# Kernel optimization log

Hardware: AMD Instinct MI355X
Metric: run time of the kernel (lower is better)

Reference implementation:

```python
"""Two consecutive layers of a hybrid diffusion / flow-matching backbone over latent tokens with an un-noised context prefix.

Inputs:
  x      (BATCH, SEQ, D_MODEL)      noisy latent tokens on a flattened grid (row = t // GRID_W, col = t % GRID_W)
  c      (BATCH, D_MODEL)           per-sample conditioning vector (timestep + pooled condition)
  ctx    (BATCH, CTX_LEN, D_MODEL)  context tokens (prefix of the same trunk, no positions)
  c_ctx  (D_MODEL,)                 learned constant modulation vector for context tokens
  plus all learned parameters (stacked over layers).
Output:
  latent stream (BATCH, SEQ, D_MODEL).

Layer 0 (even): windowed GQA with sink logits (A) || multi-scale pooling (B), then ConvFFN.
Layer 1 (odd) : chunked spatial-gating MLP (C) || 2-D Fourier mixing (D), then ConvFFN.
"""
import jax, jax.numpy as jnp
from jax import lax

D_MODEL = 2048
BATCH = 1
SEQ = 8192
DEPTH = 2

GRID_W = 64
CTX_LEN = 256
MIX_WIDTH = D_MODEL
HEAD_DIM = 128
A_Q_HEADS = (MIX_WIDTH // 2) // HEAD_DIM
A_KV_HEADS = 2
A_GROUP = A_Q_HEADS // A_KV_HEADS
A_Q_DIM = A_Q_HEADS * HEAD_DIM
A_KV_DIM = A_KV_HEADS * HEAD_DIM
WINDOW = 128
BLOCK = 128
ROPE_THETA = 10000.0
AXIS_DIM = HEAD_DIM // 2
ATTN_SCALE = HEAD_DIM ** -0.5
NEG_INF = -1e30
B_GROUPS = 4
B_WIDTH = MIX_WIDTH // 2
B_GROUP_DIM = B_WIDTH // B_GROUPS
POOL_WINDOWS = (2, 4, 8, 16)
AB_IN = A_Q_DIM + 2 * A_KV_DIM + B_WIDTH
C_WIDTH = MIX_WIDTH // 2
C_GROUPS = 4
C_GROUP_DIM = C_WIDTH // C_GROUPS
CHUNK = 128
D_WIDTH = MIX_WIDTH - C_WIDTH
D_GROUPS = 8
D_GROUP_DIM = D_WIDTH // D_GROUPS
CD_IN = 2 * C_WIDTH + D_WIDTH
D_FF = ((8 * D_MODEL // 3 + 255) // 256) * 256
N_EVEN = (DEPTH + 1) // 2
N_ODD = DEPTH // 2
EPS = 1e-6


def _rms(x, g):
    xf = x.astype(jnp.float32)
    y = xf * lax.rsqrt(jnp.mean(xf * xf, axis=-1, keepdims=True) + EPS)
    return (y * g.astype(jnp.float32)).astype(x.dtype)


def _modulate(h, shift, scale):
    return h * (1 + scale) + shift


def _axial_angles(n):
    rows = n // GRID_W
    row = jnp.repeat(jnp.arange(rows, dtype=jnp.float32), GRID_W)
    col = jnp.tile(jnp.arange(GRID_W, dtype=jnp.float32), rows)
    inv = ROPE_THETA ** (-jnp.arange(0, AXIS_DIM, 2, dtype=jnp.float32) / AXIS_DIM)
    return row[:, None] * inv[None, :], col[:, None] * inv[None, :]


def _rope_half(x, ang):
    x1, x2 = jnp.split(x, 2, axis=-1)
    cos = jnp.cos(ang)[:, None, :]
    sin = jnp.sin(ang)[:, None, :]
    return jnp.concatenate([x1 * cos - x2 * sin, x2 * cos + x1 * sin], axis=-1)


def _rope_2d(x, ang_r, ang_c):
    xf = x.astype(jnp.float32)
    xr, xc = jnp.split(xf, 2, axis=-1)
    return jnp.concatenate([_rope_half(xr, ang_r), _rope_half(xc, ang_c)], axis=-1).astype(x.dtype)


def _window_attention(q, k, v, kc, vc, sink):
    B, N = q.shape[0], q.shape[1]
    nb = N // BLOCK
    L = kc.shape[1]
    qb = q.reshape(B, nb, BLOCK, A_KV_HEADS, A_GROUP, HEAD_DIM)

    def band(t):
        tp = jnp.pad(t, ((0, 0), (BLOCK, BLOCK), (0, 0), (0, 0))).reshape(B, nb + 2, BLOCK, A_KV_HEADS, HEAD_DIM)
        return jnp.concatenate([tp[:, :-2], tp[:, 1:-1], tp[:, 2:]], axis=2)

    kw, vw = band(k), band(v)
    qpos = jnp.arange(N).reshape(nb, BLOCK)
    kpos = (jnp.arange(nb)[:, None] - 1) * BLOCK + jnp.arange(3 * BLOCK)[None, :]
    valid = ((jnp.abs(qpos[:, :, None] - kpos[:, None, :]) <= WINDOW)
             & (kpos[:, None, :] >= 0) & (kpos[:, None, :] < N))
    s_band = jnp.einsum('bnqhgd,bnkhd->bnhgqk', qb, kw).astype(jnp.float32) * ATTN_SCALE
    s_band = jnp.where(valid[None, :, None, None], s_band, NEG_INF)
    s_ctx = jnp.einsum('bnqhgd,blhd->bnhgql', qb, kc).astype(jnp.float32) * ATTN_SCALE
    s_sink = jnp.broadcast_to(sink.astype(jnp.float32).reshape(1, 1, A_KV_HEADS, A_GROUP, 1, 1),
                              (B, nb, A_KV_HEADS, A_GROUP, BLOCK, 1))
    pr = jax.nn.softmax(jnp.concatenate([s_band, s_ctx, s_sink], axis=-1), axis=-1).astype(v.dtype)
    o = (jnp.einsum('bnhgqk,bnkhd->bnqhgd', pr[..., :3 * BLOCK], vw)
         + jnp.einsum('bnhgql,blhd->bnqhgd', pr[..., 3 * BLOCK:3 * BLOCK + L], vc))
    return o.reshape(B, N, A_Q_DIM)


def _ctx_attention(q, k, v, sink):
    B, L = q.shape[0], q.shape[1]
    qg = q.reshape(B, L, A_KV_HEADS, A_GROUP, HEAD_DIM)
    s = jnp.einsum('blhgd,bmhd->bhglm', qg, k).astype(jnp.float32) * ATTN_SCALE
    s_sink = jnp.broadcast_to(sink.astype(jnp.float32).reshape(1, A_KV_HEADS, A_GROUP, 1, 1),
                              (B, A_KV_HEADS, A_GROUP, L, 1))
    pr = jax.nn.softmax(jnp.concatenate([s, s_sink], axis=-1), axis=-1)[..., :L].astype(v.dtype)
    o = jnp.einsum('bhglm,bmhd->blhgd', pr, v)
    return o.reshape(B, L, A_Q_DIM)


def _pool_mix(z, w_pool, pool_scale):
    B, N = z.shape[0], z.shape[1]
    zf = z.astype(jnp.float32)
    cs = jnp.concatenate([jnp.zeros((B, 1, B_WIDTH), jnp.float32), jnp.cumsum(zf, axis=1)], axis=1)
    cs = cs.reshape(B, N + 1, B_GROUPS, B_GROUP_DIM)
    t = jnp.arange(N)
    half = jnp.array(POOL_WINDOWS, dtype=jnp.int32) // 2
    lo = jnp.clip(t[:, None] - half[None, :], 0, N)
    hi = jnp.clip(t[:, None] + half[None, :], 0, N)
    gidx = jnp.arange(B_GROUPS)[None, :]
    mean = (cs[:, hi, gidx] - cs[:, lo, gidx]) / (hi - lo).astype(jnp.float32)[None, :, :, None]
    d = (mean - zf.reshape(B, N, B_GROUPS, B_GROUP_DIM)).astype(z.dtype)
    y = jnp.einsum('bngc,gcd->bngd', d, w_pool).reshape(B, N, B_WIDTH)
    return y * pool_scale


def _even_mix(h, hc, ang_r, ang_c, w_in, qn_g, kn_g, sink, w_pool, pool_scale, w_out, need_ctx):
    B, N = h.shape[0], h.shape[1]
    L = hc.shape[1]
    p = h @ w_in
    q = _rms(p[..., :A_Q_DIM].reshape(B, N, A_Q_HEADS, HEAD_DIM), qn_g)
    k = _rms(p[..., A_Q_DIM:A_Q_DIM + A_KV_DIM].reshape(B, N, A_KV_HEADS, HEAD_DIM), kn_g)
    v = p[..., A_Q_DIM + A_KV_DIM:A_Q_DIM + 2 * A_KV_DIM].reshape(B, N, A_KV_HEADS, HEAD_DIM)
    q = _rope_2d(q, ang_r, ang_c)
    k = _rope_2d(k, ang_r, ang_c)
    pkv = hc @ w_in[:, A_Q_DIM:A_Q_DIM + 2 * A_KV_DIM]
    kc = _rms(pkv[..., :A_KV_DIM].reshape(B, L, A_KV_HEADS, HEAD_DIM), kn_g)
    vc = pkv[..., A_KV_DIM:].reshape(B, L, A_KV_HEADS, HEAD_DIM)
    y = jnp.concatenate([_window_attention(q, k, v, kc, vc, sink),
                         _pool_mix(p[..., A_Q_DIM + 2 * A_KV_DIM:], w_pool, pool_scale)], axis=-1) @ w_out
    if not need_ctx:
        return y, None
    qc = _rms((hc @ w_in[:, :A_Q_DIM]).reshape(B, L, A_Q_HEADS, HEAD_DIM), qn_g)
    yc = jnp.concatenate([_ctx_attention(qc, kc, vc, sink),
                          _pool_mix(hc @ w_in[:, A_Q_DIM + 2 * A_KV_DIM:], w_pool, pool_scale)], axis=-1) @ w_out
    return y, yc


def _fourier_mix(f, w_fourier):
    B, N = f.shape[0], f.shape[1]
    fg = f.astype(jnp.float32).reshape(B, N, D_GROUPS, D_GROUP_DIM)
    z = jnp.fft.fftn(fg, axes=(1, 3), norm='ortho').real.astype(f.dtype)
    return z.reshape(B, N, D_WIDTH) @ w_fourier


def _odd_mix(h, w_in, v_norm_g, w_spatial, b_spatial, w_fourier, w_out):
    B, N = h.shape[0], h.shape[1]
    nc = N // CHUNK
    p = h @ w_in
    u = jax.nn.gelu(p[..., :C_WIDTH], approximate=False)
    v = _rms(jax.nn.gelu(p[..., C_WIDTH:2 * C_WIDTH], approximate=False), v_norm_g)
    vc = v.reshape(B, nc, CHUNK, C_GROUPS, C_GROUP_DIM)
    s = jnp.einsum('gpq,bkqgc->bkpgc', w_spatial, vc) + b_spatial.T[:, :, None]
    c_out = u * s.reshape(B, N, C_WIDTH)
    d_out = _fourier_mix(p[..., 2 * C_WIDTH:], w_fourier)
    return jnp.concatenate([c_out, d_out], axis=-1) @ w_out


def _dwconv3(u, w, b):
    up = jnp.pad(u, ((0, 0), (1, 1), (0, 0)))
    return up[:, :-2] * w[0] + up[:, 1:-1] * w[1] + up[:, 2:] * w[2] + b


def _conv_ffn(h, w_up, conv_w, conv_b, w_down):
    u = _dwconv3(h @ w_up, conv_w, conv_b)
    g, val = jnp.split(u, 2, axis=-1)
    return (jax.nn.silu(g) * val) @ w_down


def setup_inputs(seed: int = 0) -> dict:
    key = jax.random.key(seed)
    ks = iter(jax.random.split(key, 32))

    def nrm(shape, scale):
        return jax.random.normal(next(ks), shape, jnp.float32) * scale

    def gain(shape):
        return 1.0 + nrm(shape, 0.02)

    return {
        'x': nrm((BATCH, SEQ, D_MODEL), 1.0),
        'c': nrm((BATCH, D_MODEL), 1.0),
        'ctx': nrm((BATCH, CTX_LEN, D_MODEL), 1.0),
        'c_ctx': nrm((D_MODEL,), 1.0),
        'w_mod': nrm((DEPTH, D_MODEL, 6 * D_MODEL), D_MODEL ** -0.5),
        'b_mod': nrm((DEPTH, 6 * D_MODEL), 0.02),
        'norm1_g': gain((DEPTH, D_MODEL)),
        'norm2_g': gain((DEPTH, D_MODEL)),
        'ab_w_in': nrm((N_EVEN, D_MODEL, AB_IN), D_MODEL ** -0.5),
        'a_q_norm_g': gain((N_EVEN, HEAD_DIM)),
        'a_k_norm_g': gain((N_EVEN, HEAD_DIM)),
        'a_sink': nrm((N_EVEN, A_Q_HEADS), 0.5),
        'b_w_pool': nrm((N_EVEN, B_GROUPS, B_GROUP_DIM, B_GROUP_DIM), B_GROUP_DIM ** -0.5),
        'b_pool_scale': gain((N_EVEN, B_WIDTH)),
        'ab_w_out': nrm((N_EVEN, MIX_WIDTH, D_MODEL), MIX_WIDTH ** -0.5),
        'cd_w_in': nrm((N_ODD, D_MODEL, CD_IN), D_MODEL ** -0.5),
        'c_v_norm_g': gain((N_ODD, C_WIDTH)),
        'c_w_spatial': nrm((N_ODD, C_GROUPS, CHUNK, CHUNK), CHUNK ** -0.5),
        'c_b_spatial': gain((N_ODD, C_GROUPS, CHUNK)),
        'd_w_fourier': nrm((N_ODD, D_WIDTH, D_WIDTH), D_WIDTH ** -0.5),
        'cd_w_out': nrm((N_ODD, MIX_WIDTH, D_MODEL), MIX_WIDTH ** -0.5),
        'f_w_up': nrm((DEPTH, D_MODEL, 2 * D_FF), D_MODEL ** -0.5),
        'f_conv_w': nrm((DEPTH, 3, 2 * D_FF), 3 ** -0.5),
        'f_conv_b': nrm((DEPTH, 2 * D_FF), 0.02),
        'f_w_down': nrm((DEPTH, D_FF, D_MODEL), D_FF ** -0.5),
    }


def reference(x, c, ctx, c_ctx, w_mod, b_mod, norm1_g, norm2_g, ab_w_in, a_q_norm_g, a_k_norm_g, a_sink,
              b_w_pool, b_pool_scale, ab_w_out, cd_w_in, c_v_norm_g, c_w_spatial, c_b_spatial, d_w_fourier,
              cd_w_out, f_w_up, f_conv_w, f_conv_b, f_w_down):
    ang_r, ang_c = _axial_angles(x.shape[1])
    for layer in range(DEPTH):
        need_ctx = layer < DEPTH - 1
        is_even = layer % 2 == 0
        i = layer // 2
        mod = jax.nn.silu(c) @ w_mod[layer] + b_mod[layer]
        ml = jnp.split(mod[:, None, :], 6, axis=-1)
        mod_c = jax.nn.silu(c_ctx) @ w_mod[layer] + b_mod[layer]
        mc = jnp.split(mod_c[None, None, :], 6, axis=-1)
        h = _modulate(_rms(x, norm1_g[layer]), ml[0], ml[1])
        if is_even:
            hc = _modulate(_rms(ctx, norm1_g[layer]), mc[0], mc[1])
            y, yc = _even_mix(h, hc, ang_r, ang_c, ab_w_in[i], a_q_norm_g[i], a_k_norm_g[i], a_sink[i],
                              b_w_pool[i], b_pool_scale[i], ab_w_out[i], need_ctx)
        else:
            y = _odd_mix(h, cd_w_in[i], c_v_norm_g[i], c_w_spatial[i], c_b_spatial[i], d_w_fourier[i], cd_w_out[i])
            if need_ctx:
                hc = _modulate(_rms(ctx, norm1_g[layer]), mc[0], mc[1])
                yc = _odd_mix(hc, cd_w_in[i], c_v_norm_g[i], c_w_spatial[i], c_b_spatial[i], d_w_fourier[i], cd_w_out[i])
        x = x + ml[2] * y
        x = x + ml[5] * _conv_ffn(_modulate(_rms(x, norm2_g[layer]), ml[3], ml[4]),
                                  f_w_up[layer], f_conv_w[layer], f_conv_b[layer], f_w_down[layer])
        if need_ctx:
            ctx = ctx + mc[2] * yc
            ctx = ctx + mc[5] * _conv_ffn(_modulate(_rms(ctx, norm2_g[layer]), mc[3], mc[4]),
                                          f_w_up[layer], f_conv_w[layer], f_conv_b[layer], f_w_down[layer])
    return x
```

## Files before the change

kernel.hip:

```cpp
#include <hip/hip_runtime.h>
#include <hip/hip_cooperative_groups.h>
#include <cstdio>
#include <cstdint>
namespace cg = cooperative_groups;

#define LAS __attribute__((address_space(3)))
typedef unsigned short bf16_t;
typedef short bf16x8 __attribute__((ext_vector_type(8)));
typedef short s16x4 __attribute__((ext_vector_type(4)));
typedef float f32x4 __attribute__((ext_vector_type(4)));
typedef float f32x2 __attribute__((ext_vector_type(2)));
typedef unsigned u32x4 __attribute__((ext_vector_type(4)));
typedef unsigned u32x2 __attribute__((ext_vector_type(2)));

constexpr int NT = 8192, DM = 2048, LC = 256, MR = NT + LC;
constexpr int FF = 5632, FF2 = 11264;
constexpr float EPS = 1e-6f;
constexpr size_t MiB = 1u << 20;
constexpr size_t WS_CTL = 0, CTL_BYTES = 1 * MiB;
constexpr size_t WS_W_IN0 = 2 * MiB, WS_W_OUT0X = 12 * MiB, WS_W_OB0 = 20 * MiB, WS_W_POOL = 24 * MiB, WS_W_IN1 = 25 * MiB,
                 WS_W_OUT1X = 37 * MiB, WS_W_OB1 = 49 * MiB, WS_W_FO = 53 * MiB, WS_W_UP0 = 55 * MiB, WS_W_UP1 = 99 * MiB,
                 WS_W_DN0 = 143 * MiB, WS_W_DN1 = 165 * MiB, WS_W_SPBD = 187 * MiB, WS_W_CHD = 188 * MiB,
                 WS_W_A1 = 188 * MiB + 65536, WS_W_A2 = 188 * MiB + 262144, WS_TW = 188 * MiB + 524288;
constexpr size_t WS_H = 190 * MiB, WS_QB = 223 * MiB, WS_KB = 239 * MiB, WS_VT = 244 * MiB, WS_ZB = 249 * MiB, WS_CAT = 265 * MiB,
                 WS_U = 313 * MiB, WS_ACT = 489 * MiB, WS_YP = 313 * MiB  ,
                 WS_U1 = 577 * MiB, WS_GV = 593 * MiB, WS_PF = 609 * MiB, WS_VTN = 625 * MiB, WS_GT2 = 641 * MiB, WS_END = 673 * MiB;

enum { PH_PREP = 0, PH_NORM_A0, PH_G_IN0, PH_QKPOOL, PH_ATTN, PH_G_OUT0, PH_NORM_B0, PH_G_UP0, PH_CONV0, PH_G_DN0,
       PH_NORM_A1, PH_G_IN1, PH_G_F1, PH_G_S1, PH_G_S2, PH_G_OUT1, PH_NORM_B1, PH_G_UP1, PH_CONV1, PH_G_DN1, PH_COUNT };

constexpr int PH_REP[20] = {1, 1, 1, 1, 1, 1, 1, 1, 1, 1, 1, 1, 1, 1, 1, 1, 1, 1, 1, 1};
struct Args { const float* in[25]; float* out; unsigned char* ws; int ph_lo, ph_hi; };

struct Ctx {
    const __attribute__((address_space(4))) Args* ap; float* out; unsigned char* ws;
    int tid, lane, wave, G, bid, rep;
};
#define FIN(i) (F.ap->in[i])

__device__ __forceinline__ unsigned cvt_pk_bf16(float lo, float hi) { unsigned r; asm volatile("v_cvt_pk_bf16_f32 %0, %1, %2" : "=v"(r) : "v"(lo), "v"(hi)); return r; }
__device__ __forceinline__ float bf2f(bf16_t b) { return __uint_as_float(((unsigned)b) << 16); }
__device__ __forceinline__ float bflo(unsigned w) { return __uint_as_float(w << 16); }
__device__ __forceinline__ float bfhi(unsigned w) { return __uint_as_float(w & 0xffff0000u); }
__device__ __forceinline__ bf16_t f2bf(float f) { return (bf16_t)(cvt_pk_bf16(f, 0.f) & 0xffffu); }
__device__ __forceinline__ float wave_sum(float v) {
#pragma unroll
    for (int o = 1; o < 64; o <<= 1) v += __shfl_xor(v, o);
    return v;
}
__device__ __forceinline__ f32x2 gelu_pk(f32x2 v) {
    const f32x2 av = __builtin_elementwise_abs(v), d = av * 0.2316418882f + 1.0f;
    f32x2 t; t.x = __builtin_amdgcn_rcpf(d.x); t.y = __builtin_amdgcn_rcpf(d.y);
    f32x2 q = t * 0.5307027145f + (-0.7265760135f); q = q * t + 0.7107068705f; q = q * t + (-0.142248368f); q = q * t + 0.127414796f; q = q * t;
    const f32x2 s = (v * v) * (-0.72134752044f);
    f32x2 e; e.x = __builtin_amdgcn_exp2f(s.x); e.y = __builtin_amdgcn_exp2f(s.y);
    const f32x2 m = v * (q * e), r = v - m;
    f32x2 o; o.x = v.x < 0.f ? m.x : r.x; o.y = v.y < 0.f ? m.y : r.y; return o;
}

constexpr int BM = 256, BK = 64, HALF = 128, HTB = HALF * BK * 2, STAGE_BYTES = 8 * HTB, NXCD = 8, WGM = 8;
__device__ __forceinline__ int lds_byte(int r, int c) { const int st = (r >> 4) * 2 + (c >> 5), rr = r & 15, cc = c & 31, ob = rr * 64 + cc * 2; return st * 1024 + (ob ^ (((ob >> 9) & 1) << 5)); }
__device__ __forceinline__ void stage_rc(int b, int& R, int& C) { const int st = b / 1024, sb = b % 1024, swz = sb ^ (((sb >> 9) & 1) << 5); R = (st >> 1) * 16 + swz / 64; C = (st & 1) * 32 + (swz % 64) / 2; }
__device__ __forceinline__ int perm32(int rho) { const int n = rho >> 4, i = rho & 15; return 8 * (i >> 2) + 4 * n + (i & 3); }

struct GU { const char* A; const char* B; unsigned lda2, ldb2; int nt; int perm; unsigned hA, hB; };
enum { EK_BF16 = 0, EK_RES = 1, EK_GATE = 2, EK_TW = 3, EK_Z2 = 4 };
struct EP { int kind; bf16_t* O; unsigned ldc; unsigned hoff; int gelu; unsigned dup; unsigned choff; const float* base; float* outf; const float* vec; const bf16_t* U1p; const float* bias; };

__device__ __forceinline__ void tile_order(int L, int nM, int nN, int& pm, int& pn) {
    const int nwg = nM * nN; int wgid = L;
    { const int q = nwg / NXCD, r = nwg % NXCD, xcd = wgid % NXCD, off = wgid / NXCD; wgid = (xcd < r ? xcd * (q + 1) : r * (q + 1) + (xcd - r) * q) + off; }
    const int nig = WGM * nN, gid = wgid / nig, fm = gid * WGM, gsz = (nM - fm) < WGM ? (nM - fm) : WGM;
    pm = fm + ((wgid % nig) % gsz); pn = (wgid % nig) / gsz;
}

__device__ __forceinline__ int gemm_units(int ph) {
    switch (ph) {
        case PH_G_IN0: return 386;
        case PH_G_OUT0: return 256;
        case PH_G_UP0: case PH_G_UP1: return 32 * 44;
        case PH_G_DN0: case PH_G_DN1: return 256;
        case PH_G_IN1: return 384;
        case PH_G_F1: return 256;
        case PH_G_S1: return 256;
        case PH_G_S2: return 256;
        case PH_G_OUT1: return 256;
    }
    return 0;
}

__device__ __forceinline__ void unit_desc(const Ctx& F, int ph, int L, GU& u, EP& e) {
    unsigned char* ws = F.ws;
    e.kind = EK_BF16; e.O = nullptr; e.ldc = 0; e.hoff = 0; e.gelu = 0; e.dup = 0; e.choff = 128; u.hA = 0; u.hB = 0; e.base = nullptr; e.outf = nullptr; e.vec = nullptr; e.U1p = nullptr; e.bias = nullptr;
    u.perm = 1;
    const bf16_t* H = (const bf16_t*)(ws + WS_H);
    switch (ph) {
    case PH_G_IN0: {
        const bf16_t* W = (const bf16_t*)(ws + WS_W_IN0);
        u.lda2 = DM * 2; u.ldb2 = DM * 2; u.nt = DM / BK;
        if (L < 322) {
            int pm, pn;
            if (L < 320) tile_order(L, 32, 10, pm, pn); else { pm = 32; pn = 4 + (L - 320); }
            if (pn == 5) {
                u.A = (const char*)(W + (size_t)1280 * DM); u.B = (const char*)(H + (size_t)pm * 256 * DM);
                e.O = (bf16_t*)(ws + WS_VT) + pm * 256; e.ldc = MR;
            } else {
                u.A = (const char*)(H + (size_t)pm * 256 * DM); u.B = (const char*)(W + (size_t)pn * 256 * DM);
                if (pn < 4) { e.O = (bf16_t*)(ws + WS_QB) + (size_t)pm * 256 * 1024 + pn * 256; e.ldc = 1024; }
                else if (pn == 4) { e.O = (bf16_t*)(ws + WS_KB) + (size_t)pm * 256 * 256; e.ldc = 256; }
                else { e.O = (bf16_t*)(ws + WS_ZB) + (size_t)pm * 256 * 1024 + (pn - 6) * 256; e.ldc = 1024; }
            }
        } else if (L < 354) {
            const int f = L - 322, mo = f >> 2, g = f & 3;
            u.A = (const char*)((const bf16_t*)(ws + WS_W_OB0) + (size_t)mo * 256 * 1024 + g * 256); u.lda2 = 1024 * 2;
            u.B = (const char*)((const bf16_t*)(ws + WS_W_POOL) + (size_t)g * 65536); u.ldb2 = 256 * 2; u.nt = 4;
            e.O = (bf16_t*)(ws + WS_W_OUT0X) + (size_t)mo * 256 * 2048 + 1024 + g * 256; e.ldc = 2048;
        } else {
            const int f = L - 354, mo = f >> 2, ct = f & 3;
            u.A = (const char*)((const bf16_t*)(ws + WS_W_OB1) + (size_t)mo * 256 * 1024); u.lda2 = 1024 * 2;
            u.B = (const char*)((const bf16_t*)(ws + WS_W_FO) + (size_t)ct * 256 * 1024); u.ldb2 = 1024 * 2; u.nt = 16;
            e.O = (bf16_t*)(ws + WS_W_OUT1X) + (size_t)mo * 256 * 2048 + 1024 + ct * 256; e.ldc = 2048;
        }
        e.hoff = 128u * e.ldc;
    } break;
    case PH_G_OUT0: case PH_G_OUT1: {
        int pm, pn; tile_order(L, 32, 8, pm, pn);
        const int l1 = (ph == PH_G_OUT1); const int kd = 2048;
        u.A = (const char*)((const bf16_t*)(ws + WS_CAT) + (size_t)pm * 256 * kd); u.lda2 = kd * 2;
        u.B = (const char*)((const bf16_t*)(ws + (l1 ? WS_W_OUT1X : WS_W_OUT0X)) + (size_t)pn * 256 * kd); u.ldb2 = kd * 2; u.nt = kd / BK; u.perm = 0;
        e.kind = EK_RES; e.base = (l1 ? (const float*)F.out : FIN(0)) + (size_t)pm * 256 * DM + pn * 256; e.outf = F.out + (size_t)pm * 256 * DM + pn * 256;
        e.vec = (const float*)(ws + WS_CTL) + l1 * 12288 + 2 * DM + pn * 256;
    } break;
    case PH_G_UP0: case PH_G_UP1: {
        int pm, pn; tile_order(L, 32, 44, pm, pn);
        u.A = (const char*)(H + (size_t)pm * 256 * DM); u.lda2 = DM * 2;
        u.B = (const char*)((const bf16_t*)(ws + (ph == PH_G_UP1 ? WS_W_UP1 : WS_W_UP0)) + (size_t)pn * 256 * DM); u.ldb2 = DM * 2; u.nt = DM / BK;
        e.O = (bf16_t*)(ws + WS_U) + (size_t)pm * 256 * FF2 + pn * 256; e.ldc = FF2; e.hoff = 128u * FF2;
    } break;
    case PH_G_DN0: case PH_G_DN1: {
        int pm, pn; tile_order(L, 32, 8, pm, pn);
        const int l1 = (ph == PH_G_DN1);
        u.A = (const char*)((const bf16_t*)(ws + WS_ACT) + (size_t)pm * 256 * FF); u.lda2 = FF * 2;
        u.B = (const char*)((const bf16_t*)(ws + (l1 ? WS_W_DN1 : WS_W_DN0)) + (size_t)pn * 256 * FF); u.ldb2 = FF * 2; u.nt = FF / BK; u.perm = 0;
        e.kind = EK_RES; e.base = F.out + (size_t)pm * 256 * DM + pn * 256; e.outf = F.out + (size_t)pm * 256 * DM + pn * 256;
        e.vec = (const float*)(ws + WS_CTL) + l1 * 12288 + 5 * DM + pn * 256;
    } break;
    case PH_G_IN1: {
        int pm, pn; tile_order(L, 32, 12, pm, pn);
        u.A = (const char*)(H + (size_t)pm * 256 * DM); u.lda2 = DM * 2;
        u.B = (const char*)((const bf16_t*)(ws + WS_W_IN1) + (size_t)pn * 256 * DM); u.ldb2 = DM * 2; u.nt = DM / BK;
        const size_t dst = pn < 4 ? WS_U1 : (pn < 8 ? WS_GV : WS_PF);
        e.O = (bf16_t*)(ws + dst) + (size_t)pm * 256 * 1024 + (pn & 3) * 256; e.ldc = 1024; e.hoff = 128u * 1024; e.gelu = pn < 8;
    } break;
    case PH_G_F1: {
        const int tt = L >> 3, g = L & 7, a0 = 2 * tt;
        u.A = (const char*)(ws + WS_W_CHD); u.lda2 = 128 * 2;
        u.B = (const char*)((const bf16_t*)(ws + WS_PF) + (size_t)a0 * 1024 + g * 128); u.ldb2 = 64 * 1024 * 2; u.hB = 1024 * 2; u.nt = 2;
        e.O = (bf16_t*)(ws + WS_GT2) + (size_t)g * 128 * 16384 + a0 * 256; e.ldc = 16384; e.hoff = 128; e.choff = 256;
    } break;
    case PH_G_S1: {
        u.A = (const char*)(ws + WS_W_A1); u.lda2 = 256 * 2;
        u.B = (const char*)((const bf16_t*)(ws + WS_GT2) + (size_t)L * 256 * 256); u.ldb2 = 256 * 2; u.nt = 4;
        e.kind = EK_TW; e.O = (bf16_t*)(ws + WS_YP) + (size_t)(L * 4) * 16384; e.bias = (const float*)(ws + WS_TW);
    } break;
    case PH_G_S2: {
        if (L < 128) {
            const int dq = L >> 2, ct = L & 3;
            u.A = (const char*)(ws + WS_W_A2); u.lda2 = 512 * 2;
            u.B = (const char*)((const bf16_t*)(ws + WS_YP) + (size_t)ct * 256 * 16384 + dq * 512); u.ldb2 = 16384 * 2; u.nt = 8;
            e.kind = EK_Z2; e.O = (bf16_t*)(ws + WS_CAT) + (size_t)(4 * dq) * 2048 + 1024 + ct * 256; e.ldc = 2048;
        } else {
            const int f = L - 128, kp = f >> 2, g = f & 3;
            u.A = (const char*)((const bf16_t*)(ws + WS_W_SPBD) + (size_t)g * 65536); u.lda2 = 256 * 2;
            u.B = (const char*)((const bf16_t*)(ws + WS_VTN) + (size_t)g * 256 * 8192 + kp * 256); u.ldb2 = 8192 * 2; u.nt = 4;
            e.kind = EK_GATE; e.O = (bf16_t*)(ws + WS_CAT) + (size_t)kp * 256 * 2048 + g * 256; e.ldc = 2048; e.hoff = 128u * 2048;
            e.U1p = (const bf16_t*)(ws + WS_U1) + (size_t)kp * 256 * 1024 + g * 256; e.bias = FIN(18) + g * 128;
        }
    } break;
    default: u.A = nullptr; u.B = nullptr; u.lda2 = 0; u.ldb2 = 0; u.nt = 2; break;
    }
    if (u.hA == 0) u.hA = 128u * u.lda2;
    if (u.hB == 0) u.hB = 128u * u.ldb2;
}

constexpr size_t WS_TAB = 1 * MiB;
__device__ __forceinline__ int tab_off(int ph) {
    switch (ph) {
        case PH_G_IN0: return 0; case PH_G_OUT0: return 386; case PH_G_UP0: return 642; case PH_G_DN0: return 2050; case PH_G_IN1: return 2306;
        case PH_G_F1: return 2690; case PH_G_S1: return 2946; case PH_G_S2: return 3202; case PH_G_OUT1: return 3458; case PH_G_UP1: return 3714; case PH_G_DN1: return 5122;
    }
    return 0;
}
constexpr int TAB_UNITS = 5378;
__device__ __forceinline__ void store_rec(unsigned long long* r, const GU& u, const EP& e) {
    r[0] = (unsigned long long)u.A; r[1] = (unsigned long long)u.B; r[2] = (unsigned long long)u.lda2 | ((unsigned long long)u.ldb2 << 32);
    r[3] = (unsigned long long)(unsigned)u.nt | ((unsigned long long)(unsigned)u.perm << 32);
    r[4] = (unsigned long long)(unsigned)e.kind | ((unsigned long long)(unsigned)e.gelu << 32);
    r[5] = e.kind == EK_RES ? (unsigned long long)e.outf : (unsigned long long)e.O;
    r[6] = (unsigned long long)e.ldc | ((unsigned long long)e.hoff << 32);
    r[7] = (unsigned long long)e.dup | ((unsigned long long)e.choff << 32);
    r[10] = (unsigned long long)u.hA | ((unsigned long long)u.hB << 32);
    r[8] = e.kind == EK_RES ? (unsigned long long)e.base : (unsigned long long)e.U1p;
    r[9] = e.kind == EK_RES ? (unsigned long long)e.vec : (unsigned long long)e.bias;
}
__device__ __forceinline__ unsigned ldu(const unsigned* p) { return (unsigned)__builtin_amdgcn_readfirstlane((int)__hip_atomic_load(p, __ATOMIC_RELAXED, __HIP_MEMORY_SCOPE_AGENT)); }
__device__ __forceinline__ unsigned long long ldu64(const unsigned* p) { return (unsigned long long)ldu(p) | ((unsigned long long)ldu(p + 1) << 32); }
__device__ __forceinline__ void load_gu(const unsigned* r, GU& u) {
    u.A = (const char*)ldu64(r); u.B = (const char*)ldu64(r + 2); u.lda2 = ldu(r + 4); u.ldb2 = ldu(r + 5); u.nt = (int)ldu(r + 6); u.perm = (int)ldu(r + 7); u.hA = ldu(r + 20); u.hB = ldu(r + 21);
}
__device__ __forceinline__ void load_ep(const unsigned* r, EP& e) {
    e.kind = (int)ldu(r + 8); e.gelu = (int)ldu(r + 9);
    const unsigned long long p5 = ldu64(r + 10); e.O = (bf16_t*)p5; e.outf = (float*)p5;
    e.ldc = ldu(r + 12); e.hoff = ldu(r + 13); e.dup = ldu(r + 14); e.choff = ldu(r + 15);
    const unsigned long long p8 = ldu64(r + 16), p9 = ldu64(r + 18);
    e.base = (const float*)p8; e.U1p = (const bf16_t*)p8; e.vec = (const float*)p9; e.bias = (const float*)p9;
}

__device__ __forceinline__ bool kind_ok(int ph, int kind) {
    const bool res = (ph == PH_G_OUT0) | (ph == PH_G_OUT1) | (ph == PH_G_DN0) | (ph == PH_G_DN1);
    if (kind == EK_RES) return res;
    if (kind == EK_GATE || kind == EK_Z2) return ph == PH_G_S2;
    if (kind == EK_TW) return ph == PH_G_S1;
    return !res && ph != PH_G_S1 && ph != PH_G_S2;
}
__device__ __forceinline__ void run_epilogue(const Ctx& F, int ph, const EP& e, const f32x4 (&acc)[2][2][4][2], int wr, int wc, int fr, int fq) {
    asm volatile("" : "+v"(fr), "+v"(fq));
    if (kind_ok(ph, EK_BF16)) {
        const unsigned col0 = wc * 32 + 8 * fq;
#pragma unroll
        for (int ai = 0; ai < 2; ++ai)
#pragma unroll
            for (int m = 0; m < 4; ++m) {
                bf16_t* rowp = e.O + (size_t)ai * e.hoff + (size_t)(wr * 64 + m * 16 + fr) * e.ldc + col0;
#pragma unroll
                for (int bj = 0; bj < 2; ++bj) {
                    f32x4 v0 = acc[ai][bj][m][0], v1 = acc[ai][bj][m][1];
                    if (e.gelu) { f32x2 a = gelu_pk((f32x2){v0[0], v0[1]}), b = gelu_pk((f32x2){v0[2], v0[3]}), c = gelu_pk((f32x2){v1[0], v1[1]}), d = gelu_pk((f32x2){v1[2], v1[3]});
                        v0 = (f32x4){a.x, a.y, b.x, b.y}; v1 = (f32x4){c.x, c.y, d.x, d.y}; }
                    u32x4 w; w.x = cvt_pk_bf16(v0[0], v0[1]); w.y = cvt_pk_bf16(v0[2], v0[3]); w.z = cvt_pk_bf16(v1[0], v1[1]); w.w = cvt_pk_bf16(v1[2], v1[3]);
                    *(u32x4*)(rowp + (size_t)bj * e.choff) = w;
                    if (e.dup) *(u32x4*)(rowp + (size_t)bj * e.choff + e.dup) = w;
                }
            }
    } else if (kind_ok(ph, EK_RES)) {
        const int col0 = wc * 32 + 4 * fq;
#pragma unroll
        for (int bj = 0; bj < 2; ++bj)
#pragma unroll
            for (int n = 0; n < 2; ++n) {
                f32x4 bs[2][4];
                const f32x4 mv = *(const f32x4*)(e.vec + col0 + bj * HALF + n * 16);
#pragma unroll
                for (int ai = 0; ai < 2; ++ai)
#pragma unroll
                    for (int m = 0; m < 4; ++m) bs[ai][m] = *(const f32x4*)(e.base + (size_t)(ai * HALF + wr * 64 + m * 16 + fr) * DM + col0 + bj * HALF + n * 16);
                asm volatile("" ::: "memory");
#pragma unroll
                for (int ai = 0; ai < 2; ++ai)
#pragma unroll
                    for (int m = 0; m < 4; ++m) {
                        const size_t off = (size_t)(ai * HALF + wr * 64 + m * 16 + fr) * DM + col0 + bj * HALF + n * 16;
                        float* dst = e.outf;
                        if (PH_REP[ph] > 1 && F.rep + 1 < PH_REP[ph]) dst = (float*)(F.ws + WS_U) + (e.outf - F.out);
                        *(f32x4*)(dst + off) = bs[ai][m] + mv * acc[ai][bj][m][n];
                    }
                asm volatile("" ::: "memory");
            }
    } else if (kind_ok(ph, EK_GATE) && e.kind == EK_GATE) {
        const unsigned col0 = wc * 32 + 8 * fq;
#pragma unroll
        for (int ai = 0; ai < 2; ++ai) {
            u32x4 uu[4][2]; float bsv[4];
#pragma unroll
            for (int m = 0; m < 4; ++m) {
                const int r = wr * 64 + m * 16 + fr;
                bsv[m] = e.bias[r];
                const bf16_t* up = e.U1p + (size_t)(ai * HALF + r) * 1024 + col0;
                uu[m][0] = *(const u32x4*)up; uu[m][1] = *(const u32x4*)(up + HALF);
            }
            asm volatile("" ::: "memory");
#pragma unroll
            for (int m = 0; m < 4; ++m) {
                const int r = wr * 64 + m * 16 + fr;
                bf16_t* rowp = e.O + (size_t)ai * e.hoff + (size_t)r * e.ldc + col0;
#pragma unroll
                for (int bj = 0; bj < 2; ++bj) {
                    const u32x4 u4 = uu[m][bj];
                    const f32x4 v0 = acc[ai][bj][m][0] + bsv[m], v1 = acc[ai][bj][m][1] + bsv[m];
                    u32x4 w;
                    w.x = cvt_pk_bf16(bflo(u4.x) * v0[0], bfhi(u4.x) * v0[1]); w.y = cvt_pk_bf16(bflo(u4.y) * v0[2], bfhi(u4.y) * v0[3]);
                    w.z = cvt_pk_bf16(bflo(u4.z) * v1[0], bfhi(u4.z) * v1[1]); w.w = cvt_pk_bf16(bflo(u4.w) * v1[2], bfhi(u4.w) * v1[3]);
                    *(u32x4*)(rowp + bj * HALF) = w;
                }
            }
            asm volatile("" ::: "memory");
        }
    } else if (kind_ok(ph, EK_Z2) && e.kind == EK_Z2) {
        const unsigned col0 = wc * 32 + 8 * fq;
#pragma unroll
        for (int ai = 0; ai < 2; ++ai)
#pragma unroll
            for (int m = 0; m < 4; ++m) {
                bf16_t* rowp = e.O + (size_t)((m * 16 + fr) * 128 + 2 * ai + wr) * e.ldc + col0;
#pragma unroll
                for (int bj = 0; bj < 2; ++bj) {
                    const f32x4 v0 = acc[ai][bj][m][0], v1 = acc[ai][bj][m][1];
                    u32x4 w; w.x = cvt_pk_bf16(v0[0], v0[1]); w.y = cvt_pk_bf16(v0[2], v0[3]); w.z = cvt_pk_bf16(v1[0], v1[1]); w.w = cvt_pk_bf16(v1[2], v1[3]);
                    *(u32x4*)(rowp + bj * HALF) = w;
                }
            }
    } else if (kind_ok(ph, EK_TW)) {
        const int a0 = 32 * (wc & 1) + 8 * fq;
        const float* twc = e.bias; const float* tws = e.bias + 8192;
#pragma unroll
        for (int m = 0; m < 4; ++m) {
            const int d = wr * 64 + m * 16 + fr;
            const f32x4 c0 = *(const f32x4*)(twc + d * 64 + a0), c1 = *(const f32x4*)(twc + d * 64 + a0 + 4);
            const f32x4 s0 = *(const f32x4*)(tws + d * 64 + a0), s1 = *(const f32x4*)(tws + d * 64 + a0 + 4);
#pragma unroll
            for (int bj = 0; bj < 2; ++bj) {
                const f32x4 r0 = acc[0][bj][m][0], r1 = acc[0][bj][m][1], i0 = acc[1][bj][m][0], i1 = acc[1][bj][m][1];
                const f32x4 yr0 = r0 * c0 + i0 * s0, yr1 = r1 * c1 + i1 * s1, yi0 = i0 * c0 - r0 * s0, yi1 = i1 * c1 - r1 * s1;
                bf16_t* p = e.O + (size_t)(2 * bj + (wc >> 1)) * 16384 + d * 128 + a0;
                u32x4 w; w.x = cvt_pk_bf16(yr0[0], yr0[1]); w.y = cvt_pk_bf16(yr0[2], yr0[3]); w.z = cvt_pk_bf16(yr1[0], yr1[1]); w.w = cvt_pk_bf16(yr1[2], yr1[3]);
                *(u32x4*)p = w;
                w.x = cvt_pk_bf16(yi0[0], yi0[1]); w.y = cvt_pk_bf16(yi0[2], yi0[3]); w.z = cvt_pk_bf16(yi1[0], yi1[1]); w.w = cvt_pk_bf16(yi1[2], yi1[3]);
                *(u32x4*)(p + 64) = w;
            }
        }
    }
}

__device__ __forceinline__ void filler_items(const Ctx& F, LAS unsigned char* lds, int ph, int first_idle);
__device__ __forceinline__ void gemm_phase(const Ctx& F, LAS unsigned char* lds, int ph) {
    const int tid = F.tid, wid = F.wave, lane = F.lane, wr = wid >> 2, wc = wid & 3, fr = lane & 15, fq = lane >> 4;
    const int nunits = gemm_units(ph);
    int Rr, Cc; stage_rc(tid * 16, Rr, Cc);
    const unsigned Ra = (unsigned)Rr, Rp = (unsigned)((Rr & ~31) + perm32(Rr & 31)), C2 = (unsigned)Cc * 2u;
    const unsigned ldsw = (unsigned)wid * 1024u;
    const int aoff = lds_byte(wr * 64 + fr, fq * 8), boff = lds_byte(wc * 32 + fr, fq * 8);
#define PG8_SA(b, h) (((b) * 2 + (h)) * HTB)
#define PG8_SB(b, h) ((4 + (b) * 2 + (h)) * HTB)
#define PG8_STAGE(bufoff, gbase, Rv, ld2) do { const unsigned _vo = (Rv) * (ld2) + C2; const char* _g = (gbase); \
        __builtin_amdgcn_global_load_lds((const unsigned*)(_g + _vo), (LAS unsigned*)(lds + (bufoff) + ldsw), 16, 0, 0); \
        __builtin_amdgcn_global_load_lds((const unsigned*)(_g + (size_t)64 * (ld2) + _vo), (LAS unsigned*)(lds + (bufoff) + ldsw + 8192), 16, 0, 0); } while (0)
#define PG8_LDA(dst, b, h) do { _Pragma("unroll") for (int m = 0; m < 4; ++m) _Pragma("unroll") for (int k = 0; k < 2; ++k) dst[m][k] = *(const LAS bf16x8*)(lds + PG8_SA(b, h) + aoff + m * 2048 + k * 1024); } while (0)
#define PG8_LDB(dst, b, h) do { _Pragma("unroll") for (int n = 0; n < 2; ++n) _Pragma("unroll") for (int k = 0; k < 2; ++k) dst[n][k] = *(const LAS bf16x8*)(lds + PG8_SB(b, h) + boff + n * 2048 + k * 1024); } while (0)
#define PG8_MMA(ai, bj, At, Bt) do { __builtin_amdgcn_s_setprio(1); _Pragma("unroll") for (int m = 0; m < 4; ++m) _Pragma("unroll") for (int n = 0; n < 2; ++n) _Pragma("unroll") for (int k = 0; k < 2; ++k) \
        acc[ai][bj][m][n] = __builtin_amdgcn_mfma_f32_16x16x32_bf16(Bt[n][k], At[m][k], acc[ai][bj][m][n], 0, 0, 0); __builtin_amdgcn_s_setprio(0); } while (0)
#define PG8_WAIT_V(n) asm volatile("s_waitcnt vmcnt(" #n ")" ::: "memory")
#define PG8_WAIT_L(n) asm volatile("s_waitcnt lgkmcnt(" #n ")" ::: "memory")
#define PG8_BAR __builtin_amdgcn_s_barrier()
#define PG8_SCHED __builtin_amdgcn_sched_barrier(0)
    int L = F.bid;
    if (L >= nunits) return;
    const unsigned* tab = (const unsigned*)(F.ws + WS_TAB) + (size_t)tab_off(ph) * 32;
    GU cur;
    load_gu(tab + (size_t)L * 32, cur);
    f32x4 acc[2][2][4][2];
#pragma unroll
    for (int a = 0; a < 2; ++a)
#pragma unroll
        for (int b = 0; b < 2; ++b)
#pragma unroll
            for (int m = 0; m < 4; ++m)
#pragma unroll
                for (int n = 0; n < 2; ++n) acc[a][b][m][n] = (f32x4){0.f, 0.f, 0.f, 0.f};
    bf16x8 At[4][2], B0[2][2], B1[2][2];
    const size_t kstep = (size_t)(BK * 2);
    {
        const unsigned Rb = cur.perm ? Rp : Ra; const size_t hA = cur.hA, hB = cur.hB;
        PG8_STAGE(PG8_SB(0, 0), cur.B, Rb, cur.ldb2); PG8_STAGE(PG8_SB(0, 1), cur.B + hB, Rb, cur.ldb2); PG8_STAGE(PG8_SA(0, 0), cur.A, Ra, cur.lda2); PG8_STAGE(PG8_SA(0, 1), cur.A + hA, Ra, cur.lda2);
        if (wr == 1) PG8_BAR;
        PG8_WAIT_V(2); PG8_BAR;
        PG8_STAGE(PG8_SB(1, 0), cur.B + kstep, Rb, cur.ldb2); PG8_STAGE(PG8_SA(1, 0), cur.A + kstep, Ra, cur.lda2); PG8_STAGE(PG8_SB(1, 1), cur.B + hB + kstep, Rb, cur.ldb2);
        PG8_WAIT_V(6); PG8_BAR;
    }
    for (;;) {
        const int Ln = L + F.G; const bool has_next = Ln < nunits;
        const char* cA = cur.A; const char* cB = cur.B; const int nt = cur.nt;
        const size_t hAc = cur.hA;
        for (int t = 0; t < nt; t += 2) {
            const bool last = (t == nt - 2);
            const char* a1 = cA + (size_t)(t + 1) * kstep;
            const char* a2 = cA + (size_t)(t + 2) * kstep; const char* b2 = cB + (size_t)(t + 2) * kstep;
            unsigned la2 = cur.lda2, lb2 = cur.ldb2; int pm2 = cur.perm; size_t hA2 = cur.hA, hB2 = cur.hB;
            if (last) { GU n2 = cur; if (has_next) load_gu(tab + (size_t)Ln * 32, n2); a2 = n2.A; b2 = n2.B; la2 = n2.lda2; lb2 = n2.ldb2; pm2 = n2.perm; hA2 = n2.hA; hB2 = n2.hB; }
            const unsigned Rb2 = pm2 ? Rp : Ra;
            const char* a3 = a2 + kstep; const char* b3 = b2 + kstep;
            PG8_LDB(B0, 0, 0); PG8_LDB(B1, 0, 1); PG8_SCHED; PG8_LDA(At, 0, 0); PG8_STAGE(PG8_SA(1, 1), a1 + hAc, Ra, cur.lda2);
            PG8_WAIT_V(8); PG8_WAIT_L(0); PG8_BAR; PG8_MMA(0, 0, At, B0); PG8_MMA(0, 1, At, B1); PG8_BAR; PG8_SCHED;
            PG8_LDA(At, 0, 1); PG8_STAGE(PG8_SB(0, 0), b2, Rb2, lb2); PG8_STAGE(PG8_SB(0, 1), b2 + hB2, Rb2, lb2); PG8_STAGE(PG8_SA(0, 0), a2, Ra, la2);
            PG8_WAIT_V(8); PG8_WAIT_L(0); PG8_BAR; PG8_MMA(1, 0, At, B0); PG8_MMA(1, 1, At, B1); PG8_BAR; PG8_SCHED;
            PG8_LDB(B0, 1, 0); PG8_LDB(B1, 1, 1); PG8_SCHED; PG8_LDA(At, 1, 0); PG8_STAGE(PG8_SA(0, 1), a2 + hA2, Ra, la2);
            PG8_WAIT_V(8); PG8_WAIT_L(0); PG8_BAR; PG8_MMA(0, 0, At, B0); PG8_MMA(0, 1, At, B1); PG8_BAR; PG8_SCHED;
            PG8_LDA(At, 1, 1); PG8_STAGE(PG8_SB(1, 0), b3, Rb2, lb2); PG8_STAGE(PG8_SB(1, 1), b3 + hB2, Rb2, lb2); PG8_STAGE(PG8_SA(1, 0), a3, Ra, la2);
            PG8_WAIT_V(8); PG8_WAIT_L(0); PG8_BAR; PG8_MMA(1, 0, At, B0); PG8_MMA(1, 1, At, B1); PG8_BAR; PG8_SCHED;
        }
        if (wr == 0) PG8_BAR;
        { EP ce; load_ep(tab + (size_t)L * 32, ce); run_epilogue(F, ph, ce, acc, wr, wc, fr, fq); }
        if (!has_next) break;
#pragma unroll
        for (int a = 0; a < 2; ++a)
#pragma unroll
            for (int b = 0; b < 2; ++b)
#pragma unroll
                for (int m = 0; m < 4; ++m)
#pragma unroll
                    for (int n = 0; n < 2; ++n) acc[a][b][m][n] = (f32x4){0.f, 0.f, 0.f, 0.f};
        L = Ln; load_gu(tab + (size_t)L * 32, cur);
        if (wr == 1) PG8_BAR;
    }
    PG8_WAIT_V(0);
    PG8_BAR;
    if (ph == PH_G_IN0 && F.bid >= 130) filler_items(F, lds, ph, 130);
    if ((ph == PH_G_UP0 || ph == PH_G_IN1) && F.bid >= 128) filler_items(F, lds, ph, 128);
#undef PG8_SA
#undef PG8_SB
#undef PG8_STAGE
#undef PG8_LDA
#undef PG8_LDB
#undef PG8_MMA
#undef PG8_WAIT_V
#undef PG8_WAIT_L
#undef PG8_BAR
#undef PG8_SCHED
}

constexpr int TR_SCR = 64 * 65 * 4;
struct TJ { const float* W; int ldw; bf16_t* WT; int ldt; int k0, n0; };
__device__ __forceinline__ TJ tr_decode(const Ctx& F, int list, int it) {
    unsigned char* ws = F.ws; TJ j; int nblk;
    constexpr int IUP = 32 * 176, IDN = 88 * 32, IIN1 = 32 * 48, UP1A = 1792;
    if (list == 0) {
        constexpr int I0 = 32 * 40, I1 = 16 * 32;
        if (it < I0) { j.W = FIN(8); j.ldw = 2560; nblk = 40; j.WT = (bf16_t*)(ws + WS_W_IN0); j.ldt = 2048; }
        else if ((it -= I0) < I1) { j.W = FIN(14); j.ldw = 2048; nblk = 32; j.WT = (bf16_t*)(ws + WS_W_OUT0X); j.ldt = 2048; }
        else if ((it -= I1) < I1) { j.W = FIN(14) + (size_t)1024 * 2048; j.ldw = 2048; nblk = 32; j.WT = (bf16_t*)(ws + WS_W_OB0); j.ldt = 1024; }
        else if ((it -= I1) < I1) { j.W = FIN(20); j.ldw = 2048; nblk = 32; j.WT = (bf16_t*)(ws + WS_W_OUT1X); j.ldt = 2048; }
        else { it -= I1; j.W = FIN(20) + (size_t)1024 * 2048; j.ldw = 2048; nblk = 32; j.WT = (bf16_t*)(ws + WS_W_OB1); j.ldt = 1024; }
    } else if (list == 1) { j.W = FIN(21); j.ldw = FF2; nblk = 176; j.WT = (bf16_t*)(ws + WS_W_UP0); j.ldt = 2048; }
    else if (list == 2) {
        if (it < IDN) { j.W = FIN(24); j.ldw = 2048; nblk = 32; j.WT = (bf16_t*)(ws + WS_W_DN0); j.ldt = FF; }
        else if ((it -= IDN) < IIN1) { j.W = FIN(15); j.ldw = 3072; nblk = 48; j.WT = (bf16_t*)(ws + WS_W_IN1); j.ldt = 2048; }
        else { it -= IIN1; j.W = FIN(21) + (size_t)DM * FF2; j.ldw = FF2; nblk = 176; j.WT = (bf16_t*)(ws + WS_W_UP1); j.ldt = 2048; }
    } else {
        if (it < IUP - UP1A) { it += UP1A; j.W = FIN(21) + (size_t)DM * FF2; j.ldw = FF2; nblk = 176; j.WT = (bf16_t*)(ws + WS_W_UP1); j.ldt = 2048; }
        else { it -= IUP - UP1A; j.W = FIN(24) + (size_t)FF * DM; j.ldw = 2048; nblk = 32; j.WT = (bf16_t*)(ws + WS_W_DN1); j.ldt = FF; }
    }
    j.k0 = 64 * (it / nblk); j.n0 = 64 * (it % nblk);
    return j;
}
__device__ __forceinline__ int tr_count(int list) {
    constexpr int IUP = 32 * 176, IDN = 88 * 32, IIN1 = 32 * 48, UP1A = 1792;
    return list == 0 ? 32 * 40 + 4 * 16 * 32 : list == 1 ? IUP : list == 2 ? IDN + IIN1 + UP1A : (IUP - UP1A) + IDN;
}
__device__ __forceinline__ void tr_load(const TJ& j, f32x4 (&v)[16], int lane) {
    const int kl = lane >> 4, nl = (lane & 15) * 4;
#pragma unroll
    for (int i = 0; i < 16; ++i) v[i] = __builtin_nontemporal_load((const f32x4*)(j.W + (size_t)(j.k0 + i * 4 + kl) * j.ldw + j.n0 + nl));
}
__device__ __forceinline__ void tr_store(const TJ& j, const f32x4 (&v)[16], LAS float* scr, int lane) {
    const int kl = lane >> 4, nl = (lane & 15) * 4;
#pragma unroll
    for (int i = 0; i < 16; ++i) { LAS float* d = scr + (i * 4 + kl) * 65 + nl; d[0] = v[i][0]; d[1] = v[i][1]; d[2] = v[i][2]; d[3] = v[i][3]; }
    asm volatile("s_waitcnt lgkmcnt(0)" ::: "memory");
    const int c = lane & 7;
#pragma unroll
    for (int q = 0; q < 8; ++q) { const int n = (lane >> 3) + 8 * q; const LAS float* sp = scr + (8 * c) * 65 + n;
        u32x4 o; o.x = cvt_pk_bf16(sp[0 * 65], sp[1 * 65]); o.y = cvt_pk_bf16(sp[2 * 65], sp[3 * 65]); o.z = cvt_pk_bf16(sp[4 * 65], sp[5 * 65]); o.w = cvt_pk_bf16(sp[6 * 65], sp[7 * 65]);
        *(u32x4*)(j.WT + (size_t)(j.n0 + n) * j.ldt + j.k0 + 8 * c) = o; }
    asm volatile("s_waitcnt lgkmcnt(0)" ::: "memory");
}
__device__ __forceinline__ void tr_run(const Ctx& F, LAS unsigned char* lds, int list, int first, int stride) {
    LAS float* scr = (LAS float*)(lds + F.wave * TR_SCR);
    const int total = tr_count(list);
    int it = first; if (it >= total) return;
    TJ j = tr_decode(F, list, it); f32x4 v[16]; tr_load(j, v, F.lane);
    for (;;) {
        const int itn = it + stride; const bool more = itn < total;
        TJ jn = j; f32x4 vn[16];
        if (more) { jn = tr_decode(F, list, itn); tr_load(jn, vn, F.lane); }
        tr_store(j, v, scr, F.lane);
        if (!more) break;
        j = jn; it = itn;
#pragma unroll
        for (int i = 0; i < 16; ++i) v[i] = vn[i];
    }
}

__device__ __forceinline__ void filler_items(const Ctx& F, LAS unsigned char* lds, int ph, int first_idle) {
    tr_run(F, lds, ph == PH_G_IN0 ? 1 : (ph == PH_G_UP0 ? 2 : 3), (F.bid - first_idle) * 8 + F.wave, (F.G - first_idle) * 8);
    __syncthreads();
}

__device__ __forceinline__ void phase_prep(const Ctx& F, LAS unsigned char* lds) {
    unsigned char* ws = F.ws;
    const int gw = F.bid * 8 + F.wave, NGW = F.G * 8;
    tr_run(F, lds, 0, gw, NGW);
    {
        const int gt = F.bid * 512 + F.tid, NGT = F.G * 512;
        bf16_t* wfo = (bf16_t*)(ws + WS_W_FO);
        for (int i = gt; i < 1024 * 1024 / 4; i += NGT) { const f32x4 v = *(const f32x4*)(FIN(19) + (size_t)i * 4); u32x2 o; o.x = cvt_pk_bf16(v[0], v[1]); o.y = cvt_pk_bf16(v[2], v[3]); *(u32x2*)(wfo + (size_t)i * 4) = o; }
        bf16_t* wpl = (bf16_t*)(ws + WS_W_POOL);
        for (int i = gt; i < 4 * 65536 / 4; i += NGT) { const int e0 = i * 4, g = e0 >> 16, co = e0 & 255; const f32x4 v = *(const f32x4*)(FIN(12) + e0); const f32x4 s = *(const f32x4*)(FIN(13) + g * 256 + co);
            u32x2 o; o.x = cvt_pk_bf16(v[0] * s[0], v[1] * s[1]); o.y = cvt_pk_bf16(v[2] * s[2], v[3] * s[3]); *(u32x2*)(wpl + e0) = o; }
        bf16_t* wsp = (bf16_t*)(ws + WS_W_SPBD);
        for (int i = gt; i < 4 * 65536; i += NGT) { const int g = i >> 16, p = (i >> 8) & 255, q = i & 255;
            const float v = ((p >> 7) == (q >> 7)) ? FIN(17)[g * 16384 + (p & 127) * 128 + (q & 127)] : 0.f; wsp[i] = f2bf(v); }
        bf16_t* a1 = (bf16_t*)(ws + WS_W_A1);
        for (int i = gt; i < 256 * 256; i += NGT) { const int r = i >> 8, k = i & 255, pp = r >> 7, d = r & 127, p = k >> 7, b = k & 127; const float x = (float)((b * d) & 127) * (1.0f / 64.0f);
            const float v = (pp == p ? cospif(x) : (pp == 0 ? sinpif(x) : -sinpif(x))) * 0.08838834764831845f; a1[i] = f2bf(v); }
        bf16_t* a2 = (bf16_t*)(ws + WS_W_A2);
        for (int i = gt; i < 256 * 512; i += NGT) { const int r = i >> 9, k = i & 511, dj = r >> 6, c = r & 63, dk = k >> 7, pp = (k >> 6) & 1, a = k & 63; const float x = (float)((a * c) & 63) * (1.0f / 32.0f);
            const float v = dj == dk ? (pp ? sinpif(x) : cospif(x)) * 0.125f : 0.f; a2[i] = f2bf(v); }
        float* tw = (float*)(ws + WS_TW);
        for (int i = gt; i < 8192; i += NGT) { const int d = i >> 6, a = i & 63; const float x = (float)(a * d) * (1.0f / 4096.0f); tw[i] = cospif(x); tw[8192 + i] = sinpif(x); }
        bf16_t* chd = (bf16_t*)(ws + WS_W_CHD);
        for (int i = gt; i < 256 * 128; i += NGT) { const int n = i >> 7, j = i & 127, part = n >> 7, m = n & 127; const float x = (float)((m * j) & 127) * (1.0f / 64.0f);
            const float v = (part == 0 ? cospif(x) : -sinpif(x)) * 0.08838834764831845f; chd[i] = f2bf(v); }
    }
    {
        const int gt = F.bid * 512 + F.tid, NGT = F.G * 512;
        for (int i = gt; i < TAB_UNITS; i += NGT) {
            int ph = PH_G_DN1;
            if (i < 386) ph = PH_G_IN0; else if (i < 642) ph = PH_G_OUT0; else if (i < 2050) ph = PH_G_UP0; else if (i < 2306) ph = PH_G_DN0; else if (i < 2690) ph = PH_G_IN1;
            else if (i < 2946) ph = PH_G_F1; else if (i < 3202) ph = PH_G_S1; else if (i < 3458) ph = PH_G_S2; else if (i < 3714) ph = PH_G_OUT1; else if (i < 5122) ph = PH_G_UP1;
            GU u; EP e; unit_desc(F, ph, i - tab_off(ph), u, e);
            store_rec((unsigned long long*)(ws + WS_TAB) + (size_t)i * 16, u, e);
        }
    }
}

__device__ __forceinline__ void phase_gemv(const Ctx& F, LAS unsigned char* lds) {
    float* mod = (float*)(F.ws + WS_CTL); float* modc = mod + 2 * 12288;
    LAS f32x2* red = (LAS f32x2*)lds;
    LAS float* sl = (LAS float*)(lds + 16384);
    if (F.bid < 192) {
        for (int i = F.tid; i < 4096; i += 512) { const float v = i < 2048 ? FIN(1)[i] : FIN(3)[i - 2048]; sl[i] = v / (1.f + __expf(-v)); }
        __syncthreads();
    }
    for (int it = F.bid; it < 192; it += F.G) {
        const int l = it / 96, cb = it % 96; const bool dc = (l == 0) && (cb * 128 < 4096);
        const int n0 = cb * 128 + F.lane * 2, k0 = F.wave * 256;
        const float* wp = FIN(4) + ((size_t)l * DM + k0) * 12288 + n0;
        f32x2 a = {0.f, 0.f}, ac = {0.f, 0.f};
        for (int kb = 0; kb < 256; kb += 32) {
            f32x2 w[32];
#pragma unroll
            for (int k = 0; k < 32; ++k) w[k] = __builtin_nontemporal_load((const f32x2*)(wp + (size_t)(kb + k) * 12288));
#pragma unroll
            for (int k = 0; k < 32; ++k) { a += w[k] * sl[k0 + kb + k]; if (dc) ac += w[k] * sl[2048 + k0 + kb + k]; }
        }
        __syncthreads();
        red[(F.wave * 64 + F.lane) * 2] = a; red[(F.wave * 64 + F.lane) * 2 + 1] = ac;
        __syncthreads();
        if (F.tid < 64) {
            f32x2 sa = *(const f32x2*)(FIN(5) + l * 12288 + n0), sc = sa;
#pragma unroll
            for (int w8 = 0; w8 < 8; ++w8) { sa += red[(w8 * 64 + F.lane) * 2]; sc += red[(w8 * 64 + F.lane) * 2 + 1]; }
            *(f32x2*)(mod + l * 12288 + n0) = sa;
            if (dc) *(f32x2*)(modc + n0) = sc;
        }
    }
    __syncthreads();
}

__device__ __forceinline__ void norm_rows(const Ctx& F, const float* X, const float* Xc, int nrows, const float* g, const float* shift, const float* scale, const float* shiftc, const float* scalec, bf16_t* Hout) {
    const int gw = F.bid * 8 + F.wave, NGW = F.G * 8;
    for (int row0 = gw; row0 < nrows; row0 += 2 * NGW) {
        f32x4 v[2][8]; float ss[2];
#pragma unroll
        for (int h = 0; h < 2; ++h) {
            const int row = row0 + h * NGW;
            if (row < nrows) {
                const bool isc = row >= NT;
                const f32x4* xr = (const f32x4*)(isc ? Xc + (size_t)(row - NT) * DM : X + (size_t)row * DM) + F.lane;
#pragma unroll
                for (int j = 0; j < 8; ++j) v[h][j] = xr[64 * j];
            } else {
#pragma unroll
                for (int j = 0; j < 8; ++j) v[h][j] = (f32x4){0.f, 0.f, 0.f, 0.f};
            }
        }
#pragma unroll
        for (int h = 0; h < 2; ++h) { float s = 0.f;
#pragma unroll
            for (int j = 0; j < 8; ++j) s += (v[h][j][0] * v[h][j][0] + v[h][j][1] * v[h][j][1]) + (v[h][j][2] * v[h][j][2] + v[h][j][3] * v[h][j][3]);
            ss[h] = wave_sum(s); }
#pragma unroll
        for (int h = 0; h < 2; ++h) {
            const int row = row0 + h * NGW;
            if (row < nrows) {
                const bool isc = row >= NT;
                const float* shp = isc ? shiftc : shift; const float* scp = isc ? scalec : scale;
                const float rstd = 1.0f / sqrtf(ss[h] * (1.0f / DM) + EPS);
#pragma unroll
                for (int j = 0; j < 8; ++j) {
                    const int col = 4 * F.lane + 256 * j;
                    const f32x4 g4 = *(const f32x4*)(g + col), sh = *(const f32x4*)(shp + col), sc = *(const f32x4*)(scp + col);
                    const f32x4 o = (v[h][j] * rstd) * g4 * (sc + 1.0f) + sh;
                    u32x2 w; w.x = cvt_pk_bf16(o[0], o[1]); w.y = cvt_pk_bf16(o[2], o[3]);
                    *(u32x2*)(Hout + (size_t)row * DM + col) = w;
                }
            }
        }
    }
}

template <int HW> __device__ __forceinline__ void pool_item(const bf16_t* ZB, bf16_t* CAT, int t0, int c0) {
    constexpr int NR = 8 + 2 * HW;
    u32x4 rows[NR];
#pragma unroll
    for (int r = 0; r < NR; ++r) { const int tok = t0 - HW + r; rows[r] = (tok >= 0 && tok < NT) ? *(const u32x4*)(ZB + (size_t)tok * 1024 + c0) : (u32x4){0u, 0u, 0u, 0u}; }
    float s[8] = {0.f, 0.f, 0.f, 0.f, 0.f, 0.f, 0.f, 0.f};
#pragma unroll
    for (int r = 0; r < 2 * HW; ++r) { const u32x4 z = rows[r];
        s[0] += bflo(z.x); s[1] += bfhi(z.x); s[2] += bflo(z.y); s[3] += bfhi(z.y); s[4] += bflo(z.z); s[5] += bfhi(z.z); s[6] += bflo(z.w); s[7] += bfhi(z.w); }
#pragma unroll
    for (int j = 0; j < 8; ++j) {
        const int t = t0 + j; const int lo = t - HW < 0 ? 0 : t - HW, hi = t + HW > NT ? NT : t + HW;
        const float rc = 1.0f / (float)(hi - lo);
        const u32x4 z = rows[HW + j];
        u32x4 o; o.x = cvt_pk_bf16(s[0] * rc - bflo(z.x), s[1] * rc - bfhi(z.x)); o.y = cvt_pk_bf16(s[2] * rc - bflo(z.y), s[3] * rc - bfhi(z.y));
        o.z = cvt_pk_bf16(s[4] * rc - bflo(z.z), s[5] * rc - bfhi(z.z)); o.w = cvt_pk_bf16(s[6] * rc - bflo(z.w), s[7] * rc - bfhi(z.w));
        *(u32x4*)(CAT + (size_t)t * 2048 + 1024 + c0) = o;
        if (j < 7) { const u32x4 zo = rows[j], zn = rows[j + 2 * HW];
            s[0] += bflo(zn.x) - bflo(zo.x); s[1] += bfhi(zn.x) - bfhi(zo.x); s[2] += bflo(zn.y) - bflo(zo.y); s[3] += bfhi(zn.y) - bfhi(zo.y);
            s[4] += bflo(zn.z) - bflo(zo.z); s[5] += bfhi(zn.z) - bfhi(zo.z); s[6] += bflo(zn.w) - bflo(zo.w); s[7] += bfhi(zn.w) - bfhi(zo.w); }
    }
}
__device__ __forceinline__ float row16_sum(float v) {
    v += __shfl_xor(v, 1); v += __shfl_xor(v, 2); v += __shfl_xor(v, 4); v += __shfl_xor(v, 8); return v;
}
__device__ __forceinline__ void phase_qkpool(const Ctx& F) {
    unsigned char* ws = F.ws;
    const int gw = F.bid * 8 + F.wave, NGW = F.G * 8;
    bf16_t* QB = (bf16_t*)(ws + WS_QB); bf16_t* KB = (bf16_t*)(ws + WS_KB);
    const int hs = F.lane >> 4, li = F.lane & 15, half = li >> 3, i0 = 4 * (li & 7), e1 = half * 64 + i0;
    float inv[4], gq1[4], gq2[4], gk1[4], gk2[4];
#pragma unroll
    for (int j = 0; j < 4; ++j) { inv[j] = exp2f(-(float)(i0 + j) * (13.287712379549449f / 32.0f)); gq1[j] = FIN(9)[e1 + j]; gq2[j] = FIN(9)[e1 + 32 + j]; gk1[j] = FIN(10)[e1 + j]; gk2[j] = FIN(10)[e1 + 32 + j]; }
    for (int row = gw; row < MR; row += NGW) {
        const bool isctx = row >= NT;
        float cs[4], sn[4];
        const float pos = isctx ? 0.f : (float)(half == 0 ? (row >> 6) : (row & 63));
#pragma unroll
        for (int j = 0; j < 4; ++j) { const float a = pos * inv[j]; sn[j] = __sinf(a); cs[j] = __cosf(a); }
        bf16_t* ptr[3]; bool act[3]; u32x2 v1[3], v2[3];
#pragma unroll
        for (int ps = 0; ps < 3; ++ps) { const int h = ps * 4 + hs; act[ps] = h < 8 ? !isctx : (h < 10);
            ptr[ps] = h < 8 ? QB + (size_t)(isctx ? 0 : row) * 1024 + h * 128 + e1 : KB + (size_t)row * 256 + ((h - 8) & 1) * 128 + e1;
            if (act[ps]) { v1[ps] = *(const u32x2*)ptr[ps]; v2[ps] = *(const u32x2*)(ptr[ps] + 32); } else { v1[ps] = (u32x2){0u, 0u}; v2[ps] = (u32x2){0u, 0u}; } }
#pragma unroll
        for (int ps = 0; ps < 3; ++ps) {
            const bool isq = (ps * 4 + hs) < 8;
            float x1[4] = {bflo(v1[ps].x), bfhi(v1[ps].x), bflo(v1[ps].y), bfhi(v1[ps].y)}, x2[4] = {bflo(v2[ps].x), bfhi(v2[ps].x), bflo(v2[ps].y), bfhi(v2[ps].y)};
            float ss = 0.f;
#pragma unroll
            for (int j = 0; j < 4; ++j) ss += x1[j] * x1[j] + x2[j] * x2[j];
            ss = row16_sum(ss);
            const float r = 1.0f / sqrtf(ss * (1.0f / 128.0f) + EPS);
            float o1[4], o2[4];
#pragma unroll
            for (int j = 0; j < 4; ++j) { const float y1 = x1[j] * r * (isq ? gq1[j] : gk1[j]), y2 = x2[j] * r * (isq ? gq2[j] : gk2[j]); o1[j] = y1 * cs[j] - y2 * sn[j]; o2[j] = y2 * cs[j] + y1 * sn[j]; }
            if (act[ps]) { u32x2 w1, w2; w1.x = cvt_pk_bf16(o1[0], o1[1]); w1.y = cvt_pk_bf16(o1[2], o1[3]); w2.x = cvt_pk_bf16(o2[0], o2[1]); w2.y = cvt_pk_bf16(o2[2], o2[3]);
                *(u32x2*)ptr[ps] = w1; *(u32x2*)(ptr[ps] + 32) = w2; }
        }
    }
    const bf16_t* ZB = (const bf16_t*)(ws + WS_ZB); bf16_t* CAT = (bf16_t*)(ws + WS_CAT);
    const int gt = F.bid * 512 + F.tid, NGT = F.G * 512;
    for (int id = gt; id < (NT / 8) * 128; id += NGT) {
        const int t0 = (id >> 7) * 8, c0 = (id & 127) * 8, g = c0 >> 8;
        if (g == 0) pool_item<1>(ZB, CAT, t0, c0); else if (g == 1) pool_item<2>(ZB, CAT, t0, c0); else if (g == 2) pool_item<4>(ZB, CAT, t0, c0); else pool_item<8>(ZB, CAT, t0, c0);
    }
}

__device__ __forceinline__ void phase_attn(const Ctx& F, LAS unsigned char* lds) {
    unsigned char* ws = F.ws;
    const bf16_t* QB = (const bf16_t*)(ws + WS_QB); const bf16_t* KB = (const bf16_t*)(ws + WS_KB); const bf16_t* VT = (const bf16_t*)(ws + WS_VT);
    bf16_t* CAT = (bf16_t*)(ws + WS_CAT);
    LAS bf16_t* Ks = (LAS bf16_t*)lds;
    LAS bf16_t* Vs = (LAS bf16_t*)(lds + 64 * 272);
    const int lane = F.lane, w = F.wave, fr = lane & 15, fq = lane >> 4, tid = F.tid;
    const float cexp = 0.08838834764831845f * 1.4426950408889634f;
    for (int L = F.bid; L < 512; L += F.G) {
        const int qb = L >> 3, hq = L & 7, hk = hq >> 2;
        const int qrow = qb * 128 + w * 16 + fr;
        bf16x8 qf[4];
#pragma unroll
        for (int ks = 0; ks < 4; ++ks) qf[ks] = *(const bf16x8*)(QB + (size_t)qrow * 1024 + hq * 128 + ks * 32 + fq * 8);
        f32x4 o[8];
#pragma unroll
        for (int d = 0; d < 8; ++d) o[d] = (f32x4){0.f, 0.f, 0.f, 0.f};
        float mrun = -1e30f, lrun = 0.f;
        u32x4 kreg[2], vreg[2];
        int ti = 0;
#define ATT_TILE(ti_, ks_, mk_) do { if ((ti_) < 2) { ks_ = qb * 128 + (ti_) * 64; mk_ = 0; } else if ((ti_) < 4) { ks_ = (qb - 1) * 128 + ((ti_) - 2) * 64; mk_ = 1; } \
            else if ((ti_) < 6) { ks_ = (qb + 1) * 128 + ((ti_) - 4) * 64; mk_ = 2; } else { ks_ = NT + ((ti_) - 6) * 64; mk_ = 0; } } while (0)
#define ATT_SKIP(ti_) (((ti_) >= 2 && (ti_) < 4 && qb == 0) || ((ti_) >= 4 && (ti_) < 6 && qb == 63))
#define ATT_LOAD(ks_) do { _Pragma("unroll") for (int it = 0; it < 2; ++it) { const int id = tid + 512 * it; \
                kreg[it] = *(const u32x4*)(KB + (size_t)((ks_) + (id >> 4)) * 256 + hk * 128 + (id & 15) * 8); \
                vreg[it] = *(const u32x4*)(VT + (size_t)(hk * 128 + (id >> 3)) * MR + (ks_) + (id & 7) * 8); } } while (0)
        { int ks0, mk0; ATT_TILE(0, ks0, mk0); (void)mk0; ATT_LOAD(ks0); }
        for (; ti < 10; ) {
            int kstart, mk; ATT_TILE(ti, kstart, mk);
            int tn = ti + 1; while (tn < 10 && ATT_SKIP(tn)) ++tn;
            __syncthreads();
#pragma unroll
            for (int it = 0; it < 2; ++it) { const int id = tid + 512 * it;
                *(LAS u32x4*)(Ks + (id >> 4) * 136 + (id & 15) * 8) = kreg[it];
                *(LAS u32x4*)(Vs + (id >> 3) * 72 + (id & 7) * 8) = vreg[it]; }
            if (tn < 10) { int ksn, mkn; ATT_TILE(tn, ksn, mkn); (void)mkn; ATT_LOAD(ksn); }
            ti = tn;
            __syncthreads();
            f32x4 s[4];
#pragma unroll
            for (int sub = 0; sub < 4; ++sub) {
                s[sub] = (f32x4){0.f, 0.f, 0.f, 0.f};
#pragma unroll
                for (int ks = 0; ks < 4; ++ks) {
                    const bf16x8 kf = *(const LAS bf16x8*)(Ks + (sub * 16 + fr) * 136 + ks * 32 + fq * 8);
                    s[sub] = __builtin_amdgcn_mfma_f32_16x16x32_bf16(kf, qf[ks], s[sub], 0, 0, 0);
                }
            }
            if (mk) {
#pragma unroll
                for (int sub = 0; sub < 4; ++sub)
#pragma unroll
                    for (int j = 0; j < 4; ++j) { const int kpos = kstart + sub * 16 + fq * 4 + j; const int df = mk == 1 ? qrow - kpos : kpos - qrow; if (df > 128) s[sub][j] = -1e30f; }
            }
            float tm = -1e30f;
#pragma unroll
            for (int sub = 0; sub < 4; ++sub)
#pragma unroll
                for (int j = 0; j < 4; ++j) tm = fmaxf(tm, s[sub][j]);
            tm = fmaxf(tm, __shfl_xor(tm, 16)); tm = fmaxf(tm, __shfl_xor(tm, 32));
            const float mnew = fmaxf(mrun, tm);
            const float alpha = exp2f((mrun - mnew) * cexp);
            mrun = mnew;
            float ps = 0.f;
#pragma unroll
            for (int sub = 0; sub < 4; ++sub)
#pragma unroll
                for (int j = 0; j < 4; ++j) { const float p = exp2f((s[sub][j] - mnew) * cexp); s[sub][j] = p; ps += p; }
            lrun = lrun * alpha + ps;
#pragma unroll
            for (int d = 0; d < 8; ++d) o[d] = o[d] * alpha;
#pragma unroll
            for (int kk = 0; kk < 2; ++kk) {
                u32x4 pw; pw.x = cvt_pk_bf16(s[2 * kk][0], s[2 * kk][1]); pw.y = cvt_pk_bf16(s[2 * kk][2], s[2 * kk][3]);
                pw.z = cvt_pk_bf16(s[2 * kk + 1][0], s[2 * kk + 1][1]); pw.w = cvt_pk_bf16(s[2 * kk + 1][2], s[2 * kk + 1][3]);
                const bf16x8 pf = __builtin_bit_cast(bf16x8, pw);
#pragma unroll
                for (int d = 0; d < 8; ++d) {
                    const LAS bf16_t* vp = Vs + (d * 16 + fr) * 72 + kk * 32 + fq * 4;
                    const u32x2 lo = *(const LAS u32x2*)vp, hi = *(const LAS u32x2*)(vp + 16);
                    u32x4 vw; vw.x = lo.x; vw.y = lo.y; vw.z = hi.x; vw.w = hi.y;
                    o[d] = __builtin_amdgcn_mfma_f32_16x16x32_bf16(__builtin_bit_cast(bf16x8, vw), pf, o[d], 0, 0, 0);
                }
            }
        }
#undef ATT_TILE
#undef ATT_SKIP
#undef ATT_LOAD
        lrun += __shfl_xor(lrun, 16); lrun += __shfl_xor(lrun, 32);
        lrun += exp2f(FIN(11)[hq] * 1.4426950408889634f - mrun * cexp);
        const float rl = 1.0f / lrun;
#pragma unroll
        for (int d = 0; d < 8; ++d) {
            u32x2 wv; wv.x = cvt_pk_bf16(o[d][0] * rl, o[d][1] * rl); wv.y = cvt_pk_bf16(o[d][2] * rl, o[d][3] * rl);
            *(u32x2*)(CAT + (size_t)qrow * 2048 + hq * 128 + d * 16 + fq * 4) = wv;
        }
    }
    __syncthreads();
}

__device__ __forceinline__ void phase_conv(const Ctx& F, int layer) {
    unsigned char* ws = F.ws;
    const bf16_t* U = (const bf16_t*)(ws + WS_U); bf16_t* ACT = (bf16_t*)(ws + WS_ACT);
    const float* cw = FIN(22) + (size_t)layer * 3 * FF2; const float* cb = FIN(23) + (size_t)layer * FF2;
    const int gw = F.bid * 8 + F.wave, NGW = F.G * 8;
    for (int it = gw; it < 256 * 11; it += NGW) {
        const int tc = it / 11, cbk = it % 11; const int c0 = cbk * 512 + F.lane * 8, t0 = tc * 32;
        float wg[3][8], wv[3][8], bg[8], bv[8];
#pragma unroll
        for (int r = 0; r < 3; ++r)
#pragma unroll
            for (int j = 0; j < 8; j += 4) { const f32x4 a = *(const f32x4*)(cw + (size_t)r * FF2 + c0 + j), b = *(const f32x4*)(cw + (size_t)r * FF2 + FF + c0 + j);
                wg[r][j] = a[0]; wg[r][j + 1] = a[1]; wg[r][j + 2] = a[2]; wg[r][j + 3] = a[3]; wv[r][j] = b[0]; wv[r][j + 1] = b[1]; wv[r][j + 2] = b[2]; wv[r][j + 3] = b[3]; }
#pragma unroll
        for (int j = 0; j < 8; j += 4) { const f32x4 a = *(const f32x4*)(cb + c0 + j), b = *(const f32x4*)(cb + FF + c0 + j);
            bg[j] = a[0]; bg[j + 1] = a[1]; bg[j + 2] = a[2]; bg[j + 3] = a[3]; bv[j] = b[0]; bv[j + 1] = b[1]; bv[j + 2] = b[2]; bv[j + 3] = b[3]; }
        const u32x4 zero = {0u, 0u, 0u, 0u};
        u32x4 pg, pv, cg_, cv;
        if (t0 > 0) { pg = *(const u32x4*)(U + (size_t)(t0 - 1) * FF2 + c0); pv = *(const u32x4*)(U + (size_t)(t0 - 1) * FF2 + FF + c0); } else { pg = zero; pv = zero; }
        cg_ = *(const u32x4*)(U + (size_t)t0 * FF2 + c0); cv = *(const u32x4*)(U + (size_t)t0 * FF2 + FF + c0);
        for (int tb = t0; tb < t0 + 32; tb += 8) {
            u32x4 rg[8], rv[8];
#pragma unroll
            for (int q = 0; q < 8; ++q) { const int tt = tb + 1 + q;
                if (tt < NT) { rg[q] = *(const u32x4*)(U + (size_t)tt * FF2 + c0); rv[q] = *(const u32x4*)(U + (size_t)tt * FF2 + FF + c0); } else { rg[q] = zero; rv[q] = zero; } }
#pragma unroll
            for (int q8 = 0; q8 < 8; ++q8) {
                const int t = tb + q8; const u32x4 ng = rg[q8], nv = rv[q8];
                float og[8], ov[8];
#pragma unroll
                for (int q = 0; q < 4; ++q) {
                    og[2 * q] = wg[0][2 * q] * bflo(pg[q]) + wg[1][2 * q] * bflo(cg_[q]) + wg[2][2 * q] * bflo(ng[q]) + bg[2 * q];
                    og[2 * q + 1] = wg[0][2 * q + 1] * bfhi(pg[q]) + wg[1][2 * q + 1] * bfhi(cg_[q]) + wg[2][2 * q + 1] * bfhi(ng[q]) + bg[2 * q + 1];
                    ov[2 * q] = wv[0][2 * q] * bflo(pv[q]) + wv[1][2 * q] * bflo(cv[q]) + wv[2][2 * q] * bflo(nv[q]) + bv[2 * q];
                    ov[2 * q + 1] = wv[0][2 * q + 1] * bfhi(pv[q]) + wv[1][2 * q + 1] * bfhi(cv[q]) + wv[2][2 * q + 1] * bfhi(nv[q]) + bv[2 * q + 1];
                }
                float r[8];
#pragma unroll
                for (int j = 0; j < 8; ++j) r[j] = og[j] / (1.f + __expf(-og[j])) * ov[j];
                u32x4 o; o.x = cvt_pk_bf16(r[0], r[1]); o.y = cvt_pk_bf16(r[2], r[3]); o.z = cvt_pk_bf16(r[4], r[5]); o.w = cvt_pk_bf16(r[6], r[7]);
                *(u32x4*)(ACT + (size_t)t * FF + c0) = o;
                pg = cg_; pv = cv; cg_ = ng; cv = nv;
            }
        }
    }
}

__device__ __forceinline__ void phase_vtn(const Ctx& F, LAS unsigned char* lds) {
    unsigned char* ws = F.ws;
    const bf16_t* GV = (const bf16_t*)(ws + WS_GV); bf16_t* VTN = (bf16_t*)(ws + WS_VTN);
    LAS bf16_t* tile = (LAS bf16_t*)lds;
    LAS float* rs = (LAS float*)(lds + 32 * 1032 * 2);
    const float* gn = FIN(16);
    for (int it = F.bid; it < 256; it += F.G) {
        const int t0 = it * 32;
        __syncthreads();
#pragma unroll
        for (int i = 0; i < 8; ++i) { const int id = F.tid + 512 * i, r = id >> 7, c = (id & 127) * 8; *(LAS u32x4*)(tile + r * 1032 + c) = *(const u32x4*)(GV + (size_t)(t0 + r) * 1024 + c); }
        __syncthreads();
#pragma unroll
        for (int i = 0; i < 4; ++i) { const int r = F.wave * 4 + i; float s = 0.f;
#pragma unroll
            for (int j = 0; j < 2; ++j) { const u32x4 z = *(const LAS u32x4*)(tile + r * 1032 + (F.lane + 64 * j) * 8);
                s += bflo(z.x) * bflo(z.x) + bfhi(z.x) * bfhi(z.x) + bflo(z.y) * bflo(z.y) + bfhi(z.y) * bfhi(z.y) + bflo(z.z) * bflo(z.z) + bfhi(z.z) * bfhi(z.z) + bflo(z.w) * bflo(z.w) + bfhi(z.w) * bfhi(z.w); }
            s = wave_sum(s); if (F.lane == 0) rs[r] = 1.0f / sqrtf(s * (1.0f / 1024.0f) + EPS); }
        __syncthreads();
#pragma unroll
        for (int i = 0; i < 8; ++i) { const int id = F.tid + 512 * i, c = id >> 2, tq = id & 3; const float gc = gn[c];
            float v[8];
#pragma unroll
            for (int j = 0; j < 8; ++j) v[j] = bf2f(tile[(tq * 8 + j) * 1032 + c]) * rs[tq * 8 + j] * gc;
            u32x4 o; o.x = cvt_pk_bf16(v[0], v[1]); o.y = cvt_pk_bf16(v[2], v[3]); o.z = cvt_pk_bf16(v[4], v[5]); o.w = cvt_pk_bf16(v[6], v[7]);
            *(u32x4*)(VTN + (size_t)c * 8192 + t0 + tq * 8) = o; }
    }
    __syncthreads();
}


#define XB_TMO      128
#define XB_XCNT(j)  (256  + 64 * (j))
#define XB_XSUB(j)  (1280 + 64 * (j))
#define XB_XGEN(j)  (2304 + 64 * (j))
#define XB_TOP      3328
#define XB_TOPGEN   3392
#define XCD_BAR_WORDS 3456
#define XB_SPIN_CAP (1u << 18)
__device__ __forceinline__ unsigned xb_ld(unsigned* p)              { return __hip_atomic_load(p, __ATOMIC_RELAXED, __HIP_MEMORY_SCOPE_AGENT); }
__device__ __forceinline__ unsigned xb_add(unsigned* p, unsigned v) { return __hip_atomic_fetch_add(p, v, __ATOMIC_RELAXED, __HIP_MEMORY_SCOPE_AGENT); }
__device__ __forceinline__ unsigned xb_xcc_id() { return (unsigned)__builtin_amdgcn_s_getreg((3 << 11) | 20) & 0xFu; }
#define XB_SPIN(cond, bar) do { unsigned _sp = 0; while (cond) { __builtin_amdgcn_s_sleep(1); \
    if ((++_sp & 255u) == 0u) { if (xb_ld(&(bar)[XB_TMO])) break; if (_sp > XB_SPIN_CAP) { atomicAdd(&(bar)[XB_TMO], 1u); break; } } } } while (0)
struct XcdBarrier { unsigned* bar; unsigned x; volatile LAS unsigned* st; };
__device__ __forceinline__ XcdBarrier xcd_barrier_post(unsigned* bar, volatile LAS unsigned* st) {
    XcdBarrier b; b.bar = bar; b.x = xb_xcc_id(); b.st = st;
    if (threadIdx.x == 0) (void)xb_add(&bar[XB_XCNT(b.x)], 1u);
    return b;
}
__device__ __forceinline__ void xcd_barrier_complete(unsigned* bar, unsigned x, unsigned& nloc, unsigned& nx) {
    const unsigned G = gridDim.x * gridDim.y * gridDim.z;
    unsigned sum, cnt, mine, sp = 0u;
    for (;;) {
        sum = 0u; cnt = 0u; mine = 0u;
#pragma unroll
        for (unsigned j = 0; j < 16; ++j) { const unsigned c = xb_ld(&bar[XB_XCNT(j)]); sum += c; cnt += (c > 0u) ? 1u : 0u; mine = (j == x) ? c : mine; }
        if (sum == G) break;
        __builtin_amdgcn_s_sleep(1);
        if ((++sp & 255u) == 0u) { if (xb_ld(&bar[XB_TMO])) break; if (sp > XB_SPIN_CAP) { atomicAdd(&bar[XB_TMO], 1u); break; } }
    }
    nloc = mine > 0u ? mine : 1u; nx = cnt > 0u ? cnt : 1u;
}
__device__ __forceinline__ void xcd_barrier(const XcdBarrier& b) {
    asm volatile("s_waitcnt vmcnt(0)" ::: "memory");
    __syncthreads();
    if (threadIdx.x == 0) {
        unsigned* bar = b.bar;
        __builtin_amdgcn_s_waitcnt(0);
        unsigned nloc = b.st[0], nx = b.st[1];
        if (nloc == 0u) { xcd_barrier_complete(bar, b.x, nloc, nx); b.st[0] = nloc; b.st[1] = nx; }
        const unsigned old = xb_add(&bar[XB_XSUB(b.x)], 1u);
        const unsigned gen = old / nloc;
        if (old + 1u == (gen + 1u) * nloc) {
            __builtin_amdgcn_fence(__ATOMIC_RELEASE, "agent");
            asm volatile("s_waitcnt vmcnt(0)" ::: "memory");
            const unsigned og = xb_add(&bar[XB_TOP], 1u);
            const unsigned tg = og / nx;
            if (og + 1u == (tg + 1u) * nx) xb_add(&bar[XB_TOPGEN], 1u);
            else XB_SPIN(xb_ld(&bar[XB_TOPGEN]) == tg, bar);
            __builtin_amdgcn_fence(__ATOMIC_ACQUIRE, "agent");
            xb_add(&bar[XB_XGEN(b.x)], 1u);
            asm volatile("s_waitcnt vmcnt(0)" ::: "memory");
        } else {
            XB_SPIN(xb_ld(&bar[XB_XGEN(b.x)]) == gen, bar);
            __builtin_amdgcn_fence(__ATOMIC_ACQUIRE, "agent");
            asm volatile("s_waitcnt vmcnt(0)" ::: "memory");
        }
    }
    __syncthreads();
}
constexpr size_t WS_BAR = 512 * 1024;

constexpr int MISC_OFF = 8 * TR_SCR + 1024, LDS_BYTES = MISC_OFF + 1024;
static_assert(MISC_OFF >= STAGE_BYTES && LDS_BYTES <= 160 * 1024, "LDS map");
__global__ void __launch_bounds__(512, 2) fwd_mega(Args args) {
    extern __shared__ __attribute__((aligned(16))) unsigned char lds_raw[];
    LAS unsigned char* lds = (LAS unsigned char*)lds_raw;
    cg::grid_group grid = cg::this_grid();
    Ctx F;
    F.ap = nullptr; F.out = nullptr; F.ws = nullptr; F.rep = 0;
    F.tid = threadIdx.x; F.lane = F.tid & 63; F.wave = __builtin_amdgcn_readfirstlane(F.tid >> 6); F.G = gridDim.x; F.bid = blockIdx.x;
    const int lo = args.ph_lo, hi = args.ph_hi;
    if (lo < 0) grid.sync();
    volatile LAS unsigned* misc = (volatile LAS unsigned*)(lds + MISC_OFF);
    if (threadIdx.x < 16) misc[threadIdx.x] = 0u;
    __syncthreads();
    XcdBarrier xbar; xbar.bar = (unsigned*)(args.ws + WS_BAR); xbar.x = 0; xbar.st = misc;
    if (hi - lo > 1) xbar = xcd_barrier_post((unsigned*)(args.ws + WS_BAR), misc);
#define PH_BEGIN(k) if (lo <= (k) && (k) < hi) { { int t = threadIdx.x; asm volatile("" : "+v"(t)); F.tid = t; F.lane = t & 63; F.wave = __builtin_amdgcn_readfirstlane(t >> 6); \
          const __attribute__((address_space(4))) Args* ap = (const __attribute__((address_space(4))) Args*)__builtin_amdgcn_kernarg_segment_ptr(); \
          asm volatile("" : "+s"(ap)); F.ap = ap; F.ws = ap->ws; F.out = ap->out; } const float* mod = (const float*)(F.ws + WS_CTL); (void)mod;
#define PH_END(k) if ((k) + 1 < hi) xcd_barrier(xbar); }
#define REP(k) for (int rep_ = 0; (F.rep = rep_) < PH_REP[k]; ++rep_)
    PH_BEGIN(PH_PREP) REP(PH_PREP) { phase_gemv(F, lds); phase_prep(F, lds); } PH_END(PH_PREP)
    PH_BEGIN(PH_NORM_A0) REP(PH_NORM_A0) { norm_rows(F, FIN(0), FIN(2), MR, FIN(6), mod, mod + DM, mod + 2 * 12288, mod + 2 * 12288 + DM, (bf16_t*)(F.ws + WS_H)); } PH_END(PH_NORM_A0)
    PH_BEGIN(PH_G_IN0) REP(PH_G_IN0) { gemm_phase(F, lds, PH_G_IN0); } PH_END(PH_G_IN0)
    PH_BEGIN(PH_QKPOOL) REP(PH_QKPOOL) { phase_qkpool(F); } PH_END(PH_QKPOOL)
    PH_BEGIN(PH_ATTN) REP(PH_ATTN) { phase_attn(F, lds); } PH_END(PH_ATTN)
    PH_BEGIN(PH_G_OUT0) REP(PH_G_OUT0) { gemm_phase(F, lds, PH_G_OUT0); } PH_END(PH_G_OUT0)
    PH_BEGIN(PH_NORM_B0) REP(PH_NORM_B0) { norm_rows(F, F.out, F.out, NT, FIN(7), mod + 3 * DM, mod + 4 * DM, mod, mod, (bf16_t*)(F.ws + WS_H)); } PH_END(PH_NORM_B0)
    PH_BEGIN(PH_G_UP0) REP(PH_G_UP0) { gemm_phase(F, lds, PH_G_UP0); } PH_END(PH_G_UP0)
    PH_BEGIN(PH_CONV0) REP(PH_CONV0) { phase_conv(F, 0); } PH_END(PH_CONV0)
    PH_BEGIN(PH_G_DN0) REP(PH_G_DN0) { gemm_phase(F, lds, PH_G_DN0); } PH_END(PH_G_DN0)
    PH_BEGIN(PH_NORM_A1) REP(PH_NORM_A1) { norm_rows(F, F.out, F.out, NT, FIN(6) + DM, mod + 12288, mod + 12288 + DM, mod, mod, (bf16_t*)(F.ws + WS_H)); } PH_END(PH_NORM_A1)
    PH_BEGIN(PH_G_IN1) REP(PH_G_IN1) { gemm_phase(F, lds, PH_G_IN1); } PH_END(PH_G_IN1)
    PH_BEGIN(PH_G_F1) REP(PH_G_F1) { gemm_phase(F, lds, PH_G_F1); phase_vtn(F, lds); } PH_END(PH_G_F1)
    PH_BEGIN(PH_G_S1) REP(PH_G_S1) { gemm_phase(F, lds, PH_G_S1); } PH_END(PH_G_S1)
    PH_BEGIN(PH_G_S2) REP(PH_G_S2) { gemm_phase(F, lds, PH_G_S2); } PH_END(PH_G_S2)
    PH_BEGIN(PH_G_OUT1) REP(PH_G_OUT1) { gemm_phase(F, lds, PH_G_OUT1); } PH_END(PH_G_OUT1)
    PH_BEGIN(PH_NORM_B1) REP(PH_NORM_B1) { norm_rows(F, F.out, F.out, NT, FIN(7) + DM, mod + 12288 + 3 * DM, mod + 12288 + 4 * DM, mod, mod, (bf16_t*)(F.ws + WS_H)); } PH_END(PH_NORM_B1)
    PH_BEGIN(PH_G_UP1) REP(PH_G_UP1) { gemm_phase(F, lds, PH_G_UP1); } PH_END(PH_G_UP1)
    PH_BEGIN(PH_CONV1) REP(PH_CONV1) { phase_conv(F, 1); } PH_END(PH_CONV1)
    PH_BEGIN(PH_G_DN1) REP(PH_G_DN1) { gemm_phase(F, lds, PH_G_DN1); } PH_END(PH_G_DN1)
#undef PH_BEGIN
#undef PH_END
}

#ifndef MK_SPLIT
#define MK_SPLIT 0
#endif
extern "C" void kernel_launch(void* const* d_in, const int* in_sizes, int n_in, void* d_out, int out_size, void* d_ws, size_t ws_size, hipStream_t stream) {
    static int grid = 0;
    if (grid == 0) {
        if (n_in != 25 || out_size != NT * DM || ws_size < WS_END) { fprintf(stderr, "kernel_launch: unexpected problem (n_in %d out %d ws %zu)\n", n_in, out_size, ws_size); grid = -1; return; }
        int dev = 0, cus = 0, per_cu = 0;
        hipGetDevice(&dev); hipDeviceGetAttribute(&cus, hipDeviceAttributeMultiprocessorCount, dev);
        hipFuncSetAttribute((const void*)fwd_mega, hipFuncAttributeMaxDynamicSharedMemorySize, LDS_BYTES);
        hipOccupancyMaxActiveBlocksPerMultiprocessor(&per_cu, (const void*)fwd_mega, 512, LDS_BYTES);
        if (per_cu < 1) { fprintf(stderr, "kernel_launch: occupancy query says %d blocks per CU\n", per_cu); per_cu = 1; }
        grid = cus * 1;
        (void)hipGetLastError();
    }
    if (grid < 0) return;
    hipMemsetAsync((char*)d_ws + WS_BAR, 0, XCD_BAR_WORDS * 4, stream);
    Args a{};
    for (int i = 0; i < 25; ++i) a.in[i] = (const float*)d_in[i];
    a.out = (float*)d_out; a.ws = (unsigned char*)d_ws;
#if MK_SPLIT
    for (int ph = 0; ph < PH_COUNT; ++ph) {
        a.ph_lo = ph; a.ph_hi = ph + 1;
        hipLaunchKernelGGL(fwd_mega, dim3(grid), dim3(512), LDS_BYTES, stream, a);
    }
#else
    a.ph_lo = 0; a.ph_hi = PH_COUNT;
    void* kargs[] = {&a};
    hipError_t e = hipLaunchCooperativeKernel((const void*)fwd_mega, dim3(grid), dim3(512), kargs, LDS_BYTES, stream);
    if (e != hipSuccess) fprintf(stderr, "cooperative launch failed: %s (grid %d)\n", hipGetErrorString(e), grid);
#endif
}
```

Measured before the change: 1.833 ms.

## Fuse depthwise token conv and SwiGLU gate into the FFN up-projection epilogue

The separate conv phase after each FFN up-projection GEMM is removed. Its depthwise 3-tap token convolution, bias and SiLU gating now run in the GEMM epilogue. Each M tile covers 256 rows starting at 254*pm-1 and writes only its inner 254, so the two halo rows are recomputed by neighbouring tiles. Within a tile, rows cross lanes through ds_bpermute and cross waves through an LDS halo buffer. The weight-transpose filler work is also rebalanced across phases, so the up-projection GEMMs now use fewer blocks. This removes a grid barrier and a round trip of the wide intermediate through memory, at the cost of about 3% redundant GEMM rows, a heavier epilogue and more LDS.

```diff
diff --git a/kernel.hip b/kernel.hip
--- a/kernel.hip
+++ b/kernel.hip
@@ -64,7 +64,7 @@
 __device__ __forceinline__ int perm32(int rho) { const int n = rho >> 4, i = rho & 15; return 8 * (i >> 2) + 4 * n + (i & 3); }
 
 struct GU { const char* A; const char* B; unsigned lda2, ldb2; int nt; int perm; unsigned hA, hB; };
-enum { EK_BF16 = 0, EK_RES = 1, EK_GATE = 2, EK_TW = 3, EK_Z2 = 4 };
+enum { EK_BF16 = 0, EK_RES = 1, EK_GATE = 2, EK_TW = 3, EK_Z2 = 4, EK_CONV = 5 };
 struct EP { int kind; bf16_t* O; unsigned ldc; unsigned hoff; int gelu; unsigned dup; unsigned choff; const float* base; float* outf; const float* vec; const bf16_t* U1p; const float* bias; };
 
 __device__ __forceinline__ void tile_order(int L, int nM, int nN, int& pm, int& pn) {
@@ -78,7 +78,7 @@
     switch (ph) {
         case PH_G_IN0: return 386;
         case PH_G_OUT0: return 256;
-        case PH_G_UP0: case PH_G_UP1: return 32 * 44;
+        case PH_G_UP0: case PH_G_UP1: return 33 * 44;
         case PH_G_DN0: case PH_G_DN1: return 256;
         case PH_G_IN1: return 384;
         case PH_G_F1: return 256;
@@ -132,10 +132,12 @@
         e.vec = (const float*)(ws + WS_CTL) + l1 * 12288 + 2 * DM + pn * 256;
     } break;
     case PH_G_UP0: case PH_G_UP1: {
-        int pm, pn; tile_order(L, 32, 44, pm, pn);
-        u.A = (const char*)(H + (size_t)pm * 256 * DM); u.lda2 = DM * 2;
-        u.B = (const char*)((const bf16_t*)(ws + (ph == PH_G_UP1 ? WS_W_UP1 : WS_W_UP0)) + (size_t)pn * 256 * DM); u.ldb2 = DM * 2; u.nt = DM / BK;
-        e.O = (bf16_t*)(ws + WS_U) + (size_t)pm * 256 * FF2 + pn * 256; e.ldc = FF2; e.hoff = 128u * FF2;
+        int pm, pn; tile_order(L, 33, 44, pm, pn);
+        const int l1 = (ph == PH_G_UP1);
+        u.A = (const char*)(H + ((long)254 * pm - 1) * DM); u.lda2 = DM * 2;
+        u.B = (const char*)((const bf16_t*)(ws + (l1 ? WS_W_UP1 : WS_W_UP0)) + (size_t)pn * 128 * DM); u.ldb2 = DM * 2; u.hB = (unsigned)FF * DM * 2u; u.nt = DM / BK;
+        e.kind = EK_CONV; e.O = (bf16_t*)(ws + WS_ACT) + pn * 128; e.ldc = FF; e.dup = (unsigned)(254 * pm - 1);
+        e.base = FIN(22) + (size_t)l1 * 3 * FF2 + pn * 128; e.vec = FIN(23) + (size_t)l1 * FF2 + pn * 128;
     } break;
     case PH_G_DN0: case PH_G_DN1: {
         int pm, pn; tile_order(L, 32, 8, pm, pn);
@@ -186,12 +188,12 @@
 constexpr size_t WS_TAB = 1 * MiB;
 __device__ __forceinline__ int tab_off(int ph) {
     switch (ph) {
-        case PH_G_IN0: return 0; case PH_G_OUT0: return 386; case PH_G_UP0: return 642; case PH_G_DN0: return 2050; case PH_G_IN1: return 2306;
-        case PH_G_F1: return 2690; case PH_G_S1: return 2946; case PH_G_S2: return 3202; case PH_G_OUT1: return 3458; case PH_G_UP1: return 3714; case PH_G_DN1: return 5122;
+        case PH_G_IN0: return 0; case PH_G_OUT0: return 386; case PH_G_UP0: return 642; case PH_G_DN0: return 2094; case PH_G_IN1: return 2350;
+        case PH_G_F1: return 2734; case PH_G_S1: return 2990; case PH_G_S2: return 3246; case PH_G_OUT1: return 3502; case PH_G_UP1: return 3758; case PH_G_DN1: return 5210;
     }
     return 0;
 }
-constexpr int TAB_UNITS = 5378;
+constexpr int TAB_UNITS = 5466;
 __device__ __forceinline__ void store_rec(unsigned long long* r, const GU& u, const EP& e) {
     r[0] = (unsigned long long)u.A; r[1] = (unsigned long long)u.B; r[2] = (unsigned long long)u.lda2 | ((unsigned long long)u.ldb2 << 32);
     r[3] = (unsigned long long)(unsigned)u.nt | ((unsigned long long)(unsigned)u.perm << 32);
@@ -200,8 +202,8 @@
     r[6] = (unsigned long long)e.ldc | ((unsigned long long)e.hoff << 32);
     r[7] = (unsigned long long)e.dup | ((unsigned long long)e.choff << 32);
     r[10] = (unsigned long long)u.hA | ((unsigned long long)u.hB << 32);
-    r[8] = e.kind == EK_RES ? (unsigned long long)e.base : (unsigned long long)e.U1p;
-    r[9] = e.kind == EK_RES ? (unsigned long long)e.vec : (unsigned long long)e.bias;
+    r[8] = (e.kind == EK_RES || e.kind == EK_CONV) ? (unsigned long long)e.base : (unsigned long long)e.U1p;
+    r[9] = (e.kind == EK_RES || e.kind == EK_CONV) ? (unsigned long long)e.vec : (unsigned long long)e.bias;
 }
 __device__ __forceinline__ unsigned ldu(const unsigned* p) { return (unsigned)__builtin_amdgcn_readfirstlane((int)__hip_atomic_load(p, __ATOMIC_RELAXED, __HIP_MEMORY_SCOPE_AGENT)); }
 __device__ __forceinline__ unsigned long long ldu64(const unsigned* p) { return (unsigned long long)ldu(p) | ((unsigned long long)ldu(p + 1) << 32); }
@@ -221,9 +223,11 @@
     if (kind == EK_RES) return res;
     if (kind == EK_GATE || kind == EK_Z2) return ph == PH_G_S2;
     if (kind == EK_TW) return ph == PH_G_S1;
-    return !res && ph != PH_G_S1 && ph != PH_G_S2;
-}
-__device__ __forceinline__ void run_epilogue(const Ctx& F, int ph, const EP& e, const f32x4 (&acc)[2][2][4][2], int wr, int wc, int fr, int fq) {
+    if (kind == EK_CONV) return ph == PH_G_UP0 || ph == PH_G_UP1;
+    return !res && ph != PH_G_S1 && ph != PH_G_S2 && ph != PH_G_UP0 && ph != PH_G_UP1;
+}
+constexpr int HALO_OFF = 8 * 64 * 65 * 4 + 2048;
+__device__ __forceinline__ void run_epilogue(const Ctx& F, int ph, const EP& e, f32x4 (&acc)[2][2][4][2], int wr, int wc, int fr, int fq, LAS unsigned char* lds) {
     asm volatile("" : "+v"(fr), "+v"(fq));
     if (kind_ok(ph, EK_BF16)) {
         const unsigned col0 = wc * 32 + 8 * fq;
@@ -309,6 +313,85 @@
                     *(u32x4*)(rowp + bj * HALF) = w;
                 }
             }
+    } else if (kind_ok(ph, EK_CONV)) {
+        const int tb = (int)e.dup;
+        LAS float* halo = (LAS float*)(lds + HALO_OFF);
+        const int lane = wr * 0 + (fq << 4 | fr);
+        if (tb < 0 || tb + 255 >= NT) {
+#pragma unroll
+            for (int ai = 0; ai < 2; ++ai)
+#pragma unroll
+                for (int m = 0; m < 4; ++m) { const int tok = tb + ai * HALF + wr * 64 + m * 16 + fr;
+                    if (tok < 0 || tok >= NT) {
+#pragma unroll
+                        for (int bj = 0; bj < 2; ++bj)
+#pragma unroll
+                            for (int n = 0; n < 2; ++n) acc[ai][bj][m][n] = (f32x4){0.f, 0.f, 0.f, 0.f}; } }
+        }
+        const int hcol = 32 * wc + 8 * fq;
+#pragma unroll
+        for (int ai = 0; ai < 2; ++ai) {
+            const int blk = 2 * ai + wr;
+            if (fr == 0) {
+#pragma unroll
+                for (int bj = 0; bj < 2; ++bj)
+#pragma unroll
+                    for (int n = 0; n < 2; ++n) *(LAS f32x4*)(halo + (blk * 2 + 0) * 256 + bj * HALF + hcol + 4 * n) = acc[ai][bj][0][n]; }
+            if (fr == 15) {
+#pragma unroll
+                for (int bj = 0; bj < 2; ++bj)
+#pragma unroll
+                    for (int n = 0; n < 2; ++n) *(LAS f32x4*)(halo + (blk * 2 + 1) * 256 + bj * HALF + hcol + 4 * n) = acc[ai][bj][3][n]; }
+        }
+        asm volatile("s_waitcnt lgkmcnt(0)" ::: "memory"); __builtin_amdgcn_s_barrier(); asm volatile("" ::: "memory");
+        const int src_up = ((lane & 48) | ((fr + 15) & 15)) * 4, src_dn = ((lane & 48) | ((fr + 1) & 15)) * 4;
+        const float* cw = e.base; const float* cb = e.vec;
+#pragma unroll
+        for (int ai = 0; ai < 2; ++ai) {
+            const int blk = 2 * ai + wr;
+            unsigned outs[4][4];
+#pragma unroll
+            for (int n = 0; n < 2; ++n) {
+                const int col = hcol + 4 * n;
+                f32x4 w[2][3], bb[2], uph[2], dnh[2];
+#pragma unroll
+                for (int bj = 0; bj < 2; ++bj) {
+#pragma unroll
+                    for (int t = 0; t < 3; ++t) w[bj][t] = *(const f32x4*)(cw + (size_t)t * FF2 + bj * FF + col);
+                    bb[bj] = *(const f32x4*)(cb + bj * FF + col);
+                    uph[bj] = blk > 0 ? *(const LAS f32x4*)(halo + ((blk - 1) * 2 + 1) * 256 + bj * HALF + col) : (f32x4){0.f, 0.f, 0.f, 0.f};
+                    dnh[bj] = blk < 3 ? *(const LAS f32x4*)(halo + ((blk + 1) * 2 + 0) * 256 + bj * HALF + col) : (f32x4){0.f, 0.f, 0.f, 0.f};
+                }
+#pragma unroll
+                for (int jp = 0; jp < 2; ++jp) {
+                    float cv[2][4][2];
+#pragma unroll
+                    for (int bj = 0; bj < 2; ++bj)
+#pragma unroll
+                        for (int jj = 0; jj < 2; ++jj) { const int j = 2 * jp + jj;
+#pragma unroll
+                            for (int m = 0; m < 4; ++m) {
+                                const float cur = acc[ai][bj][m][n][j];
+                                const float prev = m == 0 ? uph[bj][j] : acc[ai][bj][m == 0 ? 0 : m - 1][n][j];
+                                const float next = m == 3 ? dnh[bj][j] : acc[ai][bj][m == 3 ? 3 : m + 1][n][j];
+                                const float xs = fr == 15 ? prev : cur, ys = fr == 0 ? next : cur;
+                                const float up = __int_as_float(__builtin_amdgcn_ds_bpermute(src_up, __float_as_int(xs)));
+                                const float dn = __int_as_float(__builtin_amdgcn_ds_bpermute(src_dn, __float_as_int(ys)));
+                                cv[bj][m][jj] = w[bj][0][j] * up + w[bj][1][j] * cur + w[bj][2][j] * dn + bb[bj][j];
+                            } }
+#pragma unroll
+                    for (int m = 0; m < 4; ++m) {
+                        const float g0 = cv[0][m][0], g1 = cv[0][m][1];
+                        outs[m][2 * n + jp] = cvt_pk_bf16(g0 / (1.f + __expf(-g0)) * cv[1][m][0], g1 / (1.f + __expf(-g1)) * cv[1][m][1]);
+                    }
+                }
+            }
+#pragma unroll
+            for (int m = 0; m < 4; ++m) {
+                const int r = ai * HALF + wr * 64 + m * 16 + fr, tok = tb + r;
+                if (r >= 1 && r <= 254 && tok < NT) { u32x4 o; o.x = outs[m][0]; o.y = outs[m][1]; o.z = outs[m][2]; o.w = outs[m][3]; *(u32x4*)(e.O + (size_t)tok * e.ldc + hcol) = o; }
+            }
+        }
     } else if (kind_ok(ph, EK_TW)) {
         const int a0 = 32 * (wc & 1) + 8 * fq;
         const float* twc = e.bias; const float* tws = e.bias + 8192;
@@ -398,7 +481,7 @@
             PG8_WAIT_V(8); PG8_WAIT_L(0); PG8_BAR; PG8_MMA(1, 0, At, B0); PG8_MMA(1, 1, At, B1); PG8_BAR; PG8_SCHED;
         }
         if (wr == 0) PG8_BAR;
-        { EP ce; load_ep(tab + (size_t)L * 32, ce); run_epilogue(F, ph, ce, acc, wr, wc, fr, fq); }
+        { EP ce; load_ep(tab + (size_t)L * 32, ce); run_epilogue(F, ph, ce, acc, wr, wc, fr, fq, lds); }
         if (!has_next) break;
 #pragma unroll
         for (int a = 0; a < 2; ++a)
@@ -414,7 +497,8 @@
     PG8_WAIT_V(0);
     PG8_BAR;
     if (ph == PH_G_IN0 && F.bid >= 130) filler_items(F, lds, ph, 130);
-    if ((ph == PH_G_UP0 || ph == PH_G_IN1) && F.bid >= 128) filler_items(F, lds, ph, 128);
+    if (ph == PH_G_IN1 && F.bid >= 128) filler_items(F, lds, ph, 128);
+    if ((ph == PH_G_UP0 || ph == PH_G_UP1) && F.bid >= 172) filler_items(F, lds, ph, 172);
 #undef PG8_SA
 #undef PG8_SB
 #undef PG8_STAGE
@@ -429,31 +513,26 @@
 
 constexpr int TR_SCR = 64 * 65 * 4;
 struct TJ { const float* W; int ldw; bf16_t* WT; int ldt; int k0, n0; };
+constexpr int TR_IUP = 32 * 176, TR_IDN = 88 * 32, TR_IIN1 = 32 * 48, TR_I0 = 32 * 40, TR_I1 = 16 * 32;
 __device__ __forceinline__ TJ tr_decode(const Ctx& F, int list, int it) {
     unsigned char* ws = F.ws; TJ j; int nblk;
-    constexpr int IUP = 32 * 176, IDN = 88 * 32, IIN1 = 32 * 48, UP1A = 1792;
     if (list == 0) {
-        constexpr int I0 = 32 * 40, I1 = 16 * 32;
-        if (it < I0) { j.W = FIN(8); j.ldw = 2560; nblk = 40; j.WT = (bf16_t*)(ws + WS_W_IN0); j.ldt = 2048; }
-        else if ((it -= I0) < I1) { j.W = FIN(14); j.ldw = 2048; nblk = 32; j.WT = (bf16_t*)(ws + WS_W_OUT0X); j.ldt = 2048; }
-        else if ((it -= I1) < I1) { j.W = FIN(14) + (size_t)1024 * 2048; j.ldw = 2048; nblk = 32; j.WT = (bf16_t*)(ws + WS_W_OB0); j.ldt = 1024; }
-        else if ((it -= I1) < I1) { j.W = FIN(20); j.ldw = 2048; nblk = 32; j.WT = (bf16_t*)(ws + WS_W_OUT1X); j.ldt = 2048; }
-        else { it -= I1; j.W = FIN(20) + (size_t)1024 * 2048; j.ldw = 2048; nblk = 32; j.WT = (bf16_t*)(ws + WS_W_OB1); j.ldt = 1024; }
+        if (it < TR_I0) { j.W = FIN(8); j.ldw = 2560; nblk = 40; j.WT = (bf16_t*)(ws + WS_W_IN0); j.ldt = 2048; }
+        else if ((it -= TR_I0) < TR_I1) { j.W = FIN(14); j.ldw = 2048; nblk = 32; j.WT = (bf16_t*)(ws + WS_W_OUT0X); j.ldt = 2048; }
+        else if ((it -= TR_I1) < TR_I1) { j.W = FIN(14) + (size_t)1024 * 2048; j.ldw = 2048; nblk = 32; j.WT = (bf16_t*)(ws + WS_W_OB0); j.ldt = 1024; }
+        else if ((it -= TR_I1) < TR_I1) { j.W = FIN(20); j.ldw = 2048; nblk = 32; j.WT = (bf16_t*)(ws + WS_W_OUT1X); j.ldt = 2048; }
+        else { it -= TR_I1; j.W = FIN(20) + (size_t)1024 * 2048; j.ldw = 2048; nblk = 32; j.WT = (bf16_t*)(ws + WS_W_OB1); j.ldt = 1024; }
     } else if (list == 1) { j.W = FIN(21); j.ldw = FF2; nblk = 176; j.WT = (bf16_t*)(ws + WS_W_UP0); j.ldt = 2048; }
     else if (list == 2) {
-        if (it < IDN) { j.W = FIN(24); j.ldw = 2048; nblk = 32; j.WT = (bf16_t*)(ws + WS_W_DN0); j.ldt = FF; }
-        else if ((it -= IDN) < IIN1) { j.W = FIN(15); j.ldw = 3072; nblk = 48; j.WT = (bf16_t*)(ws + WS_W_IN1); j.ldt = 2048; }
-        else { it -= IIN1; j.W = FIN(21) + (size_t)DM * FF2; j.ldw = FF2; nblk = 176; j.WT = (bf16_t*)(ws + WS_W_UP1); j.ldt = 2048; }
-    } else {
-        if (it < IUP - UP1A) { it += UP1A; j.W = FIN(21) + (size_t)DM * FF2; j.ldw = FF2; nblk = 176; j.WT = (bf16_t*)(ws + WS_W_UP1); j.ldt = 2048; }
-        else { it -= IUP - UP1A; j.W = FIN(24) + (size_t)FF * DM; j.ldw = 2048; nblk = 32; j.WT = (bf16_t*)(ws + WS_W_DN1); j.ldt = FF; }
-    }
+        if (it < TR_IDN) { j.W = FIN(24); j.ldw = 2048; nblk = 32; j.WT = (bf16_t*)(ws + WS_W_DN0); j.ldt = FF; }
+        else { it -= TR_IDN; j.W = FIN(15); j.ldw = 3072; nblk = 48; j.WT = (bf16_t*)(ws + WS_W_IN1); j.ldt = 2048; }
+    } else if (list == 3) { j.W = FIN(21) + (size_t)DM * FF2; j.ldw = FF2; nblk = 176; j.WT = (bf16_t*)(ws + WS_W_UP1); j.ldt = 2048; }
+    else { j.W = FIN(24) + (size_t)FF * DM; j.ldw = 2048; nblk = 32; j.WT = (bf16_t*)(ws + WS_W_DN1); j.ldt = FF; }
     j.k0 = 64 * (it / nblk); j.n0 = 64 * (it % nblk);
     return j;
 }
 __device__ __forceinline__ int tr_count(int list) {
-    constexpr int IUP = 32 * 176, IDN = 88 * 32, IIN1 = 32 * 48, UP1A = 1792;
-    return list == 0 ? 32 * 40 + 4 * 16 * 32 : list == 1 ? IUP : list == 2 ? IDN + IIN1 + UP1A : (IUP - UP1A) + IDN;
+    return list == 0 ? TR_I0 + 4 * TR_I1 : list == 1 ? TR_IUP : list == 2 ? TR_IDN + TR_IIN1 : list == 3 ? TR_IUP : TR_IDN;
 }
 __device__ __forceinline__ void tr_load(const TJ& j, f32x4 (&v)[16], int lane) {
     const int kl = lane >> 4, nl = (lane & 15) * 4;
@@ -490,7 +569,7 @@
 }
 
 __device__ __forceinline__ void filler_items(const Ctx& F, LAS unsigned char* lds, int ph, int first_idle) {
-    tr_run(F, lds, ph == PH_G_IN0 ? 1 : (ph == PH_G_UP0 ? 2 : 3), (F.bid - first_idle) * 8 + F.wave, (F.G - first_idle) * 8);
+    tr_run(F, lds, ph == PH_G_IN0 ? 1 : (ph == PH_G_UP0 ? 2 : (ph == PH_G_IN1 ? 3 : 4)), (F.bid - first_idle) * 8 + F.wave, (F.G - first_idle) * 8);
     __syncthreads();
 }
 
@@ -524,8 +603,8 @@
         const int gt = F.bid * 512 + F.tid, NGT = F.G * 512;
         for (int i = gt; i < TAB_UNITS; i += NGT) {
             int ph = PH_G_DN1;
-            if (i < 386) ph = PH_G_IN0; else if (i < 642) ph = PH_G_OUT0; else if (i < 2050) ph = PH_G_UP0; else if (i < 2306) ph = PH_G_DN0; else if (i < 2690) ph = PH_G_IN1;
-            else if (i < 2946) ph = PH_G_F1; else if (i < 3202) ph = PH_G_S1; else if (i < 3458) ph = PH_G_S2; else if (i < 3714) ph = PH_G_OUT1; else if (i < 5122) ph = PH_G_UP1;
+            if (i < 386) ph = PH_G_IN0; else if (i < 642) ph = PH_G_OUT0; else if (i < 2094) ph = PH_G_UP0; else if (i < 2350) ph = PH_G_DN0; else if (i < 2734) ph = PH_G_IN1;
+            else if (i < 2990) ph = PH_G_F1; else if (i < 3246) ph = PH_G_S1; else if (i < 3502) ph = PH_G_S2; else if (i < 3758) ph = PH_G_OUT1; else if (i < 5210) ph = PH_G_UP1;
             GU u; EP e; unit_desc(F, ph, i - tab_off(ph), u, e);
             store_rec((unsigned long long*)(ws + WS_TAB) + (size_t)i * 16, u, e);
         }
@@ -916,8 +995,8 @@
 }
 constexpr size_t WS_BAR = 512 * 1024;
 
-constexpr int MISC_OFF = 8 * TR_SCR + 1024, LDS_BYTES = MISC_OFF + 1024;
-static_assert(MISC_OFF >= STAGE_BYTES && LDS_BYTES <= 160 * 1024, "LDS map");
+constexpr int MISC_OFF = 8 * TR_SCR + 1024, LDS_BYTES = HALO_OFF + 8192;
+static_assert(MISC_OFF >= STAGE_BYTES && HALO_OFF == MISC_OFF + 1024 && LDS_BYTES <= 160 * 1024, "LDS map");
 __global__ void __launch_bounds__(512, 2) fwd_mega(Args args) {
     extern __shared__ __attribute__((aligned(16))) unsigned char lds_raw[];
     LAS unsigned char* lds = (LAS unsigned char*)lds_raw;
@@ -945,7 +1024,6 @@
     PH_BEGIN(PH_G_OUT0) REP(PH_G_OUT0) { gemm_phase(F, lds, PH_G_OUT0); } PH_END(PH_G_OUT0)
     PH_BEGIN(PH_NORM_B0) REP(PH_NORM_B0) { norm_rows(F, F.out, F.out, NT, FIN(7), mod + 3 * DM, mod + 4 * DM, mod, mod, (bf16_t*)(F.ws + WS_H)); } PH_END(PH_NORM_B0)
     PH_BEGIN(PH_G_UP0) REP(PH_G_UP0) { gemm_phase(F, lds, PH_G_UP0); } PH_END(PH_G_UP0)
-    PH_BEGIN(PH_CONV0) REP(PH_CONV0) { phase_conv(F, 0); } PH_END(PH_CONV0)
     PH_BEGIN(PH_G_DN0) REP(PH_G_DN0) { gemm_phase(F, lds, PH_G_DN0); } PH_END(PH_G_DN0)
     PH_BEGIN(PH_NORM_A1) REP(PH_NORM_A1) { norm_rows(F, F.out, F.out, NT, FIN(6) + DM, mod + 12288, mod + 12288 + DM, mod, mod, (bf16_t*)(F.ws + WS_H)); } PH_END(PH_NORM_A1)
     PH_BEGIN(PH_G_IN1) REP(PH_G_IN1) { gemm_phase(F, lds, PH_G_IN1); } PH_END(PH_G_IN1)
@@ -955,7 +1033,6 @@
     PH_BEGIN(PH_G_OUT1) REP(PH_G_OUT1) { gemm_phase(F, lds, PH_G_OUT1); } PH_END(PH_G_OUT1)
     PH_BEGIN(PH_NORM_B1) REP(PH_NORM_B1) { norm_rows(F, F.out, F.out, NT, FIN(7) + DM, mod + 12288 + 3 * DM, mod + 12288 + 4 * DM, mod, mod, (bf16_t*)(F.ws + WS_H)); } PH_END(PH_NORM_B1)
     PH_BEGIN(PH_G_UP1) REP(PH_G_UP1) { gemm_phase(F, lds, PH_G_UP1); } PH_END(PH_G_UP1)
-    PH_BEGIN(PH_CONV1) REP(PH_CONV1) { phase_conv(F, 1); } PH_END(PH_CONV1)
     PH_BEGIN(PH_G_DN1) REP(PH_G_DN1) { gemm_phase(F, lds, PH_G_DN1); } PH_END(PH_G_DN1)
 #undef PH_BEGIN
 #undef PH_END
```

Measured after the change: 1.725 ms. 5.8% less time.
